# Performance work log

Measured on AMD Instinct MI355X. Metric: run time of the kernel, lower is better.

The kernel has to match this reference:

```python
"""Hybrid bidirectional encoder block (Hymba-style parallel head groups).

One trunk layer, applied with shared weights to two request groups:
  x_prompt (BATCH, SEQ, D_MODEL), p_prompt (DEPTH, BATCH, SEQ, 256)
  x_sample (DEC_BATCH, DEC_SEQ, D_MODEL), p_sample (DEPTH, DEC_BATCH, DEC_SEQ, 256)
Returns (y_prompt (BATCH, SEQ, D_MODEL), y_sample (DEC_BATCH, DEC_SEQ, D_MODEL)).

Layer:
  n  = RMSNorm(h)
  one combined input projection -> columns split among
     group A: GQA (8 q heads, 2 kv heads), per-head RMS q/k norm, 2-D axial rotary,
              bidirectional, swept in 128-query blocks
     group B: 2-D neighbourhood attention (8 heads), min(8,ROWS) x 16 clamped window,
              key/value rows gathered per query grid row, learned 2-D relative bias
  per-group output RMSNorm, concat, one output projection, residual add
  gated MLP with centred depthwise conv (width 3) on the up-projection, residual add
  per-layer input embedding: h += sigmoid(RMSNorm(h) W_g) * (p[i] W_ple)
  final RMSNorm
"""
import math
import jax, jax.numpy as jnp
from jax import lax
import numpy as np

D_MODEL = 1024
BATCH = 32
SEQ = 2048
DEPTH = 1
DEC_BATCH = 4
DEC_SEQ = 4096

HEAD_DIM = 64
N_Q_A = 8
N_KV_A = 2
GROUP_A = N_Q_A // N_KV_A
N_HEADS_B = 8
WIDTH_A = N_Q_A * HEAD_DIM
WIDTH_B = N_HEADS_B * HEAD_DIM
MIX_WIDTH = WIDTH_A + WIDTH_B
KV_WIDTH_A = N_KV_A * HEAD_DIM
IN_PROJ_WIDTH = WIDTH_A + 2 * KV_WIDTH_A + 3 * WIDTH_B
Q_BLOCK = 128
GRID_W = 64
ROPE_AXIS_DIM = HEAD_DIM // 2
ROPE_THETA = 10000.0
NA_KH = 8
NA_KW = 16
D_FF = 2816
CONV_W = 3
PLE_DIM = 256
EPS = 1e-6


def _rmsnorm(x, g):
    x32 = x.astype(jnp.float32)
    y = x32 * lax.rsqrt(jnp.mean(x32 * x32, axis=-1, keepdims=True) + EPS)
    return (y * g.astype(jnp.float32)).astype(x.dtype)


def _rope_tables(seq):
    t = jnp.arange(seq)
    row = (t // GRID_W).astype(jnp.float32)
    col = (t % GRID_W).astype(jnp.float32)
    freqs = ROPE_THETA ** (-jnp.arange(0, ROPE_AXIS_DIM, 2, dtype=jnp.float32) / ROPE_AXIS_DIM)
    ang_r = row[:, None] * freqs[None]
    ang_c = col[:, None] * freqs[None]
    return jnp.cos(ang_r), jnp.sin(ang_r), jnp.cos(ang_c), jnp.sin(ang_c)


def _rotate(x, cos, sin):
    cos = cos[None, :, None, :].astype(x.dtype)
    sin = sin[None, :, None, :].astype(x.dtype)
    x1, x2 = jnp.split(x, 2, axis=-1)
    return jnp.concatenate([x1 * cos - x2 * sin, x2 * cos + x1 * sin], axis=-1)


def _axial_rope(x, tables):
    cos_r, sin_r, cos_c, sin_c = tables
    xr, xc = x[..., :ROPE_AXIS_DIM], x[..., ROPE_AXIS_DIM:]
    return jnp.concatenate([_rotate(xr, cos_r, sin_r), _rotate(xc, cos_c, sin_c)], axis=-1)


def _gqa_blocked(q, k, v):
    b, s, _, dh = q.shape
    nb = s // Q_BLOCK
    scale = 1.0 / math.sqrt(dh)
    qb = q.reshape(b, nb, Q_BLOCK, N_KV_A, GROUP_A, dh).transpose(1, 0, 2, 3, 4, 5)

    def block(qblk):
        sc = jnp.einsum('bqkgd,bskd->bkgqs', qblk, k, preferred_element_type=jnp.float32) * scale
        p = jax.nn.softmax(sc, axis=-1).astype(v.dtype)
        return jnp.einsum('bkgqs,bskd->bqkgd', p, v)

    o = lax.map(block, qb)
    return o.transpose(1, 0, 2, 3, 4, 5).reshape(b, s, WIDTH_A)


def _neighbourhood_attention(q, k, v, rpb):
    b, s, h, dh = q.shape
    rows = s // GRID_W
    kh = min(NA_KH, rows)
    scale = 1.0 / math.sqrt(dh)
    qg = q.reshape(b, rows, GRID_W, h, dh)
    kg = k.reshape(b, rows, GRID_W, h, dh)
    vg = v.reshape(b, rows, GRID_W, h, dh)
    r_idx = jnp.arange(rows)
    r_start = jnp.clip(r_idx - kh // 2, 0, rows - kh)
    c = jnp.arange(GRID_W)
    c_start = jnp.clip(c - NA_KW // 2, 0, GRID_W - NA_KW)
    kc = c
    col_ok = (kc[None, :] >= c_start[:, None]) & (kc[None, :] < c_start[:, None] + NA_KW)
    dc_idx = jnp.clip(kc[None, :] - c[:, None] + NA_KW - 1, 0, 2 * NA_KW - 2)
    rpb_c = rpb[:, :, dc_idx].astype(jnp.float32)

    def row_fn(args):
        r, r0, q_row = args
        k_strip = lax.dynamic_slice_in_dim(kg, r0, kh, axis=1)
        v_strip = lax.dynamic_slice_in_dim(vg, r0, kh, axis=1)
        dr_idx = r0 + jnp.arange(kh) - r + NA_KH - 1
        bias = rpb_c[:, dr_idx].transpose(0, 2, 1, 3)
        sc = jnp.einsum('bqhd,bikhd->bhqik', q_row, k_strip,
                        preferred_element_type=jnp.float32) * scale + bias[None]
        sc = jnp.where(col_ok[None, None, :, None, :], sc, -jnp.inf)
        p = jax.nn.softmax(sc.reshape(b, h, GRID_W, kh * GRID_W), axis=-1)
        p = p.reshape(b, h, GRID_W, kh, GRID_W).astype(v.dtype)
        return jnp.einsum('bhqik,bikhd->bqhd', p, v_strip)

    o = lax.map(row_fn, (r_idx, r_start, qg.transpose(1, 0, 2, 3, 4)))
    return o.transpose(1, 0, 2, 3, 4).reshape(b, s, WIDTH_B)


def _dwconv_centred(u, w, bias):
    up = jnp.pad(u, ((0, 0), (1, 1), (0, 0)))
    return up[:, :-2] * w[0] + up[:, 1:-1] * w[1] + up[:, 2:] * w[2] + bias


def _trunk(x, p, attn_norm, w_in, q_norm_a, k_norm_a, rpb_b, out_norm_a, out_norm_b,
           w_out, ffn_norm, w_up, conv_w, conv_b, w_down, ple_norm, w_ple_gate, w_ple,
           final_norm):
    b, s, _ = x.shape
    tables = _rope_tables(s)
    h = x
    for i in range(DEPTH):
        n = _rmsnorm(h, attn_norm[i])
        proj = n @ w_in[i]
        splits = np.cumsum([WIDTH_A, KV_WIDTH_A, KV_WIDTH_A, WIDTH_B, WIDTH_B])
        qa, ka, va, qb, kb, vb = jnp.split(proj, splits, axis=-1)
        qa = _rmsnorm(qa.reshape(b, s, N_Q_A, HEAD_DIM), q_norm_a[i])
        ka = _rmsnorm(ka.reshape(b, s, N_KV_A, HEAD_DIM), k_norm_a[i])
        va = va.reshape(b, s, N_KV_A, HEAD_DIM)
        qa = _axial_rope(qa, tables)
        ka = _axial_rope(ka, tables)
        out_a = _gqa_blocked(qa, ka, va)
        out_b = _neighbourhood_attention(qb.reshape(b, s, N_HEADS_B, HEAD_DIM),
                                         kb.reshape(b, s, N_HEADS_B, HEAD_DIM),
                                         vb.reshape(b, s, N_HEADS_B, HEAD_DIM), rpb_b[i])
        mixed = jnp.concatenate([_rmsnorm(out_a, out_norm_a[i]),
                                 _rmsnorm(out_b, out_norm_b[i])], axis=-1)
        h = h + mixed @ w_out[i]
        n2 = _rmsnorm(h, ffn_norm[i])
        u = _dwconv_centred(n2 @ w_up[i], conv_w[i], conv_b[i])
        a, g = jnp.split(u, 2, axis=-1)
        h = h + (a * jax.nn.gelu(g, approximate=True)) @ w_down[i]
        gate = jax.nn.sigmoid(_rmsnorm(h, ple_norm[i]) @ w_ple_gate[i])
        h = h + gate * (p[i] @ w_ple[i])
    return _rmsnorm(h, final_norm)


def setup_inputs(seed: int = 0) -> dict:
    key = jax.random.key(seed)
    ks = jax.random.split(key, 24)
    f32 = jnp.float32

    def nrm(k, shape, scale):
        return jax.random.normal(k, shape, f32) * scale

    def gain(k, shape):
        return 1.0 + 0.05 * jax.random.normal(k, shape, f32)

    return {
        "x_prompt": nrm(ks[0], (BATCH, SEQ, D_MODEL), 1.0),
        "x_sample": nrm(ks[1], (DEC_BATCH, DEC_SEQ, D_MODEL), 1.0),
        "p_prompt": nrm(ks[2], (DEPTH, BATCH, SEQ, PLE_DIM), 1.0),
        "p_sample": nrm(ks[3], (DEPTH, DEC_BATCH, DEC_SEQ, PLE_DIM), 1.0),
        "attn_norm": gain(ks[4], (DEPTH, D_MODEL)),
        "w_in": nrm(ks[5], (DEPTH, D_MODEL, IN_PROJ_WIDTH), D_MODEL ** -0.5),
        "q_norm_a": gain(ks[6], (DEPTH, HEAD_DIM)),
        "k_norm_a": gain(ks[7], (DEPTH, HEAD_DIM)),
        "rpb_b": nrm(ks[8], (DEPTH, N_HEADS_B, 2 * NA_KH - 1, 2 * NA_KW - 1), 0.1),
        "out_norm_a": gain(ks[9], (DEPTH, WIDTH_A)),
        "out_norm_b": gain(ks[10], (DEPTH, WIDTH_B)),
        "w_out": nrm(ks[11], (DEPTH, MIX_WIDTH, D_MODEL), MIX_WIDTH ** -0.5),
        "ffn_norm": gain(ks[12], (DEPTH, D_MODEL)),
        "w_up": nrm(ks[13], (DEPTH, D_MODEL, 2 * D_FF), D_MODEL ** -0.5),
        "conv_w": nrm(ks[14], (DEPTH, CONV_W, 2 * D_FF), CONV_W ** -0.5),
        "conv_b": nrm(ks[15], (DEPTH, 2 * D_FF), 0.02),
        "w_down": nrm(ks[16], (DEPTH, D_FF, D_MODEL), D_FF ** -0.5),
        "ple_norm": gain(ks[17], (DEPTH, D_MODEL)),
        "w_ple_gate": nrm(ks[18], (DEPTH, D_MODEL, D_MODEL), D_MODEL ** -0.5),
        "w_ple": nrm(ks[19], (DEPTH, PLE_DIM, D_MODEL), PLE_DIM ** -0.5),
        "final_norm": gain(ks[20], (D_MODEL,)),
    }


def reference(x_prompt, x_sample, p_prompt, p_sample, attn_norm, w_in, q_norm_a, k_norm_a,
              rpb_b, out_norm_a, out_norm_b, w_out, ffn_norm, w_up, conv_w, conv_b, w_down,
              ple_norm, w_ple_gate, w_ple, final_norm):
    y_prompt = _trunk(x_prompt, p_prompt, attn_norm, w_in, q_norm_a, k_norm_a, rpb_b,
                      out_norm_a, out_norm_b, w_out, ffn_norm, w_up, conv_w, conv_b, w_down,
                      ple_norm, w_ple_gate, w_ple, final_norm)
    y_sample = _trunk(x_sample, p_sample, attn_norm, w_in, q_norm_a, k_norm_a, rpb_b,
                      out_norm_a, out_norm_b, w_out, ffn_norm, w_up, conv_w, conv_b, w_down,
                      ple_norm, w_ple_gate, w_ple, final_norm)
    return (y_prompt, y_sample)
```

## Files before the change

### kernel.hip

```cpp
#include <hip/hip_cooperative_groups.h>
#include <hip/hip_runtime.h>
#include <cstdio>
#include <cstdint>
namespace pg8 {
#define PG8_LAS __attribute__((address_space(3)))
typedef unsigned short bf16_t;
typedef short bf16x8 __attribute__((ext_vector_type(8)));
typedef float f32x4 __attribute__((ext_vector_type(4)));
typedef unsigned u32x4 __attribute__((ext_vector_type(4)));
constexpr int BM = 256, BK = 64, HALF = 128, HTB = HALF * BK * 2  , STAGE_BYTES = 8 * HTB, NXCD = 8, WGM = 8;

__host__ __device__ __forceinline__ int lds_byte(int r, int c) { const int st = (r >> 4) * 2 + (c >> 5), rr = r & 15, cc = c & 31, ob = rr * 64 + cc * 2; return st * 1024 + (ob ^ (((ob >> 9) & 1) << 5)); }
__host__ __device__ __forceinline__ void stage_rc(int b, int& R, int& C) { const int st = b / 1024, sb = b % 1024, swz = sb ^ (((sb >> 9) & 1) << 5); R = (st >> 1) * 16 + swz / 64; C = (st & 1) * 32 + (swz % 64) / 2; }
__host__ __device__ __forceinline__ int perm32(int rho) { const int n = rho >> 4, i = rho & 15; return 8 * (i >> 2) + 4 * n + (i & 3); }

struct Unit { int pm, pn; };
struct Gemm { const bf16_t* A; const bf16_t* Bt; int M, N, K; };

struct StaticOrder {
    int nM, nN, nwg, G, c;
    __host__ __device__ void init(int M, int N, int G_, int c_) { nM = M / BM; nN = N / BM; nwg = nM * nN; G = G_; c = c_; }
    __host__ __device__ bool next(int i, Unit& u) const {
        const long L = (long)i * G + c; if (L >= nwg) return false;
        int wgid = (int)L; { const int q = nwg / NXCD, r = nwg % NXCD, xcd = wgid % NXCD, off = wgid / NXCD; wgid = (xcd < r ? xcd * (q + 1) : r * (q + 1) + (xcd - r) * q) + off; }
        const int nig = WGM * nN, gid = wgid / nig, fm = gid * WGM, gsz = (nM - fm) < WGM ? (nM - fm) : WGM;
        u.pm = fm + ((wgid % nig) % gsz); u.pn = (wgid % nig) / gsz; return true;
    }
    __device__ __forceinline__ void a_ready(const Unit&) const {}
    __device__ __forceinline__ void done(const Unit&) const {}
};

__device__ __forceinline__ unsigned cvt_pk_bf16(float lo, float hi) { unsigned r; asm volatile("v_cvt_pk_bf16_f32 %0, %1, %2" : "=v"(r) : "v"(lo), "v"(hi)); return r; }
typedef float f32x2 __attribute__((ext_vector_type(2)));
__device__ __forceinline__ f32x2 gelu_pk(f32x2 v) {
    const f32x2 av = __builtin_elementwise_abs(v), d = av * 0.2316418882f + 1.0f;
    f32x2 t; t.x = __builtin_amdgcn_rcpf(d.x); t.y = __builtin_amdgcn_rcpf(d.y);
    f32x2 q = t * 0.5307027145f + (-0.7265760135f); q = q * t + 0.7107068705f; q = q * t + (-0.142248368f); q = q * t + 0.127414796f; q = q * t;
    const f32x2 s = (v * v) * (-0.72134752044f);
    f32x2 e; e.x = __builtin_amdgcn_exp2f(s.x); e.y = __builtin_amdgcn_exp2f(s.y);
    const f32x2 m = v * (q * e), r = v - m;
    f32x2 o; o.x = v.x < 0.f ? m.x : r.x; o.y = v.y < 0.f ? m.y : r.y; return o;
}

template <int ACT  > struct EpiBf16 {
    static constexpr bool PERM = true, AFTER_DRAIN = false, MIDSCALE = false; static_assert(ACT == 0 || ACT == 1, "EpiBf16: ACT is 0 (none) or 1 (gelu_pk)");
    bf16_t* O; int ldc; const float* bias; int split_cols; size_t split_stride; float scale0;
    __device__ __forceinline__ void operator()(const f32x4 (&acc)[2][2][4][2], const Unit& u, int wr, int wc, int fr, int fq) const {
        const int row0 = u.pm * BM + wr * 64 + fr; int colt = u.pn * BM; bf16_t* base = O;
        float sc = 1.f; if (split_cols) { const int t = colt / split_cols; base += (size_t)t * split_stride; colt -= t * split_cols; if (t == 0) sc = scale0; }
        const int col0 = colt + wc * 32 + 8 * fq, bcol0 = u.pn * BM + wc * 32 + 8 * fq;
        f32x4 bv[2][2];
#pragma unroll
        for (int bj = 0; bj < 2; ++bj)
#pragma unroll
            for (int n = 0; n < 2; ++n) bv[bj][n] = bias ? *(const f32x4*)(bias + bcol0 + bj * HALF + 4 * n) : (f32x4){0.f, 0.f, 0.f, 0.f};
#pragma unroll
        for (int ai = 0; ai < 2; ++ai)
#pragma unroll
            for (int m = 0; m < 4; ++m) { bf16_t* rowp = base + (size_t)(row0 + ai * HALF + m * 16) * ldc + col0;
#pragma unroll
                for (int bj = 0; bj < 2; ++bj) { f32x4 v0 = acc[ai][bj][m][0] + bv[bj][0], v1 = acc[ai][bj][m][1] + bv[bj][1];
                    if (ACT == 1) { f32x2 a = gelu_pk((f32x2){v0[0], v0[1]}), b = gelu_pk((f32x2){v0[2], v0[3]}), c = gelu_pk((f32x2){v1[0], v1[1]}), d = gelu_pk((f32x2){v1[2], v1[3]});
                        v0 = (f32x4){a.x, a.y, b.x, b.y}; v1 = (f32x4){c.x, c.y, d.x, d.y}; }
                    v0 = v0 * sc; v1 = v1 * sc; u32x4 w; w.x = cvt_pk_bf16(v0[0], v0[1]); w.y = cvt_pk_bf16(v0[2], v0[3]); w.z = cvt_pk_bf16(v1[0], v1[1]); w.w = cvt_pk_bf16(v1[2], v1[3]);
                    *(u32x4*)(rowp + bj * HALF) = w; } }
    }
};
constexpr float RMS_EPS = 1e-6f;
__device__ __forceinline__ float f32_atomic_add(float* p, float v) { return __hip_atomic_fetch_add(p, v, __ATOMIC_RELAXED, __HIP_MEMORY_SCOPE_AGENT); }
__device__ __forceinline__ float bf_lo(unsigned w) { return __uint_as_float(w << 16); }
__device__ __forceinline__ float bf_hi(unsigned w) { return __uint_as_float(w & 0xffff0000u); }
__device__ __forceinline__ float sumsq8(const f32x4& v0, const f32x4& v1) { return (v0[0] * v0[0] + v0[1] * v0[1]) + (v0[2] * v0[2] + v0[3] * v0[3]) + (v1[0] * v1[0] + v1[1] * v1[1]) + (v1[2] * v1[2] + v1[3] * v1[3]); }
__device__ __forceinline__ u32x4 pack8(const f32x4& v0, const f32x4& v1) { u32x4 w; w.x = cvt_pk_bf16(v0[0], v0[1]); w.y = cvt_pk_bf16(v0[2], v0[3]); w.z = cvt_pk_bf16(v1[0], v1[1]); w.w = cvt_pk_bf16(v1[2], v1[3]); return w; }
struct EpiBf16Rs {
    static constexpr bool PERM = true, AFTER_DRAIN = false, MIDSCALE = false;
    bf16_t* O; int ldc; const float* ssq;
    __device__ __forceinline__ void operator()(const f32x4 (&acc)[2][2][4][2], const Unit& u, int wr, int wc, int fr, int fq) const {
        const int row0 = u.pm * BM + wr * 64 + fr, col0 = u.pn * BM + wc * 32 + 8 * fq;
#pragma unroll
        for (int ai = 0; ai < 2; ++ai)
#pragma unroll
            for (int m = 0; m < 4; ++m) { const int row = row0 + ai * HALF + m * 16; bf16_t* rowp = O + (size_t)row * ldc + col0;
                const float rs = ssq ? __builtin_amdgcn_rsqf(ssq[row] * (1.0f / 1024.0f) + RMS_EPS) : 1.0f;
#pragma unroll
                for (int bj = 0; bj < 2; ++bj) *(u32x4*)(rowp + bj * HALF) = pack8(acc[ai][bj][m][0] * rs, acc[ai][bj][m][1] * rs); }
    }
};
struct EpiOutProj {
    static constexpr bool PERM = true, AFTER_DRAIN = false, MIDSCALE = true;
    const float* base0; const float* base1; int split;
    bf16_t* hb; float* ssq; const float* ssqA; const float* ssqB;
    __device__ __forceinline__ void prep(PG8_LAS unsigned char* lds, int tid, const Unit& u, int wr, int fr) const {
        const int row0 = u.pm * BM + wr * 64 + fr; PG8_LAS f32x4* slot = (PG8_LAS f32x4*)(lds + STAGE_BYTES) + tid * 2;
#pragma unroll
        for (int ai = 0; ai < 2; ++ai) { f32x4 q;
#pragma unroll
            for (int m = 0; m < 4; ++m) { const int row = row0 + ai * HALF + m * 16;
                q[m] = __builtin_amdgcn_rsqf(ssqA[row] * (1.0f / 512.0f) + RMS_EPS) * __builtin_amdgcn_sqrtf(ssqB[row] * (1.0f / 512.0f) + RMS_EPS); }
            slot[ai] = q; }
    }
    __device__ __forceinline__ void midscale(f32x4 (&acc)[2][2][4][2], PG8_LAS unsigned char* lds, int tid) const {
        const PG8_LAS f32x4* slot = (const PG8_LAS f32x4*)(lds + STAGE_BYTES) + tid * 2;
#pragma unroll
        for (int ai = 0; ai < 2; ++ai) { const f32x4 q = slot[ai];
#pragma unroll
            for (int bj = 0; bj < 2; ++bj)
#pragma unroll
                for (int m = 0; m < 4; ++m)
#pragma unroll
                    for (int n = 0; n < 2; ++n) acc[ai][bj][m][n] *= q[m]; }
    }
    __device__ __forceinline__ void operator()(const f32x4 (&acc)[2][2][4][2], const Unit& u, int wr, int wc, int fr, int fq) const {
        const int row0 = u.pm * BM + wr * 64 + fr, col0 = u.pn * BM + wc * 32 + 8 * fq;
#pragma unroll
        for (int ai = 0; ai < 2; ++ai)
#pragma unroll
            for (int m = 0; m < 4; ++m) { const int row = row0 + ai * HALF + m * 16;
                const float* bp = (row < split ? base0 + (size_t)row * 1024 : base1 + (size_t)(row - split) * 1024) + col0;
                bf16_t* hp = hb + (size_t)row * 1024 + col0; float s = 0.f;
                const float rb = __builtin_amdgcn_rsqf(ssqB[row] * (1.0f / 512.0f) + RMS_EPS);
#pragma unroll
                for (int bj = 0; bj < 2; ++bj) { const f32x4 b0 = *(const f32x4*)(bp + bj * HALF), b1 = *(const f32x4*)(bp + bj * HALF + 4);
                    const f32x4 v0 = acc[ai][bj][m][0] * rb + b0, v1 = acc[ai][bj][m][1] * rb + b1;
                    *(u32x4*)(hp + bj * HALF) = pack8(v0, v1); s += sumsq8(v0, v1); }
                s += __shfl_xor(s, 16); s += __shfl_xor(s, 32);
                if (fq == 0) f32_atomic_add(ssq + row, s); }
    }
};
struct EpiResB {
    static constexpr bool PERM = true, AFTER_DRAIN = false, MIDSCALE = false;
    const bf16_t* hin; bf16_t* hout; float* ssq;
    __device__ __forceinline__ void operator()(const f32x4 (&acc)[2][2][4][2], const Unit& u, int wr, int wc, int fr, int fq) const {
        const int row0 = u.pm * BM + wr * 64 + fr, col0 = u.pn * BM + wc * 32 + 8 * fq;
#pragma unroll
        for (int ai = 0; ai < 2; ++ai)
#pragma unroll
            for (int m = 0; m < 4; ++m) { const int row = row0 + ai * HALF + m * 16;
                const bf16_t* bp = hin + (size_t)row * 1024 + col0; bf16_t* hp = hout + (size_t)row * 1024 + col0; float s = 0.f;
#pragma unroll
                for (int bj = 0; bj < 2; ++bj) { const u32x4 bw = *(const u32x4*)(bp + bj * HALF);
                    const f32x4 v0 = acc[ai][bj][m][0] + (f32x4){bf_lo(bw.x), bf_hi(bw.x), bf_lo(bw.y), bf_hi(bw.y)}, v1 = acc[ai][bj][m][1] + (f32x4){bf_lo(bw.z), bf_hi(bw.z), bf_lo(bw.w), bf_hi(bw.w)};
                    *(u32x4*)(hp + bj * HALF) = pack8(v0, v1); s += sumsq8(v0, v1); }
                s += __shfl_xor(s, 16); s += __shfl_xor(s, 32);
                if (fq == 0) f32_atomic_add(ssq + row, s); }
    }
};
struct EpiGate {
    static constexpr bool PERM = true, AFTER_DRAIN = false, MIDSCALE = false;
    const bf16_t* hin; const bf16_t* E; bf16_t* hout; const float* ssq_in; float* ssq_out;
    __device__ __forceinline__ void operator()(const f32x4 (&acc)[2][2][4][2], const Unit& u, int wr, int wc, int fr, int fq) const {
        const int row0 = u.pm * BM + wr * 64 + fr, col0 = u.pn * BM + wc * 32 + 8 * fq;
#pragma unroll
        for (int ai = 0; ai < 2; ++ai)
#pragma unroll
            for (int m = 0; m < 4; ++m) { const int row = row0 + ai * HALF + m * 16;
                const bf16_t* bp = hin + (size_t)row * 1024 + col0; const bf16_t* ep = E + (size_t)row * 1024 + col0; bf16_t* hp = hout + (size_t)row * 1024 + col0; float s = 0.f;
                const float rs = __builtin_amdgcn_rsqf(ssq_in[row] * (1.0f / 1024.0f) + RMS_EPS) * -1.4426950408889634f;
#pragma unroll
                for (int bj = 0; bj < 2; ++bj) { const u32x4 bw = *(const u32x4*)(bp + bj * HALF), ew = *(const u32x4*)(ep + bj * HALF);
                    const f32x4 b0 = (f32x4){bf_lo(bw.x), bf_hi(bw.x), bf_lo(bw.y), bf_hi(bw.y)}, b1 = (f32x4){bf_lo(bw.z), bf_hi(bw.z), bf_lo(bw.w), bf_hi(bw.w)};
                    const f32x4 e0 = (f32x4){bf_lo(ew.x), bf_hi(ew.x), bf_lo(ew.y), bf_hi(ew.y)}, e1 = (f32x4){bf_lo(ew.z), bf_hi(ew.z), bf_lo(ew.w), bf_hi(ew.w)};
                    f32x4 v0, v1;
#pragma unroll
                    for (int k = 0; k < 4; ++k) { const float g0 = __builtin_amdgcn_rcpf(1.0f + __builtin_amdgcn_exp2f(acc[ai][bj][m][0][k] * rs)), g1 = __builtin_amdgcn_rcpf(1.0f + __builtin_amdgcn_exp2f(acc[ai][bj][m][1][k] * rs));
                        v0[k] = b0[k] + g0 * e0[k]; v1[k] = b1[k] + g1 * e1[k]; }
                    *(u32x4*)(hp + bj * HALF) = pack8(v0, v1); s += sumsq8(v0, v1); }
                s += __shfl_xor(s, 16); s += __shfl_xor(s, 32);
                if (fq == 0) f32_atomic_add(ssq_out + row, s); }
    }
};

template <class Epi, class Sched, bool ALIGN_EPI = false, bool SP2 = false>
__device__ __forceinline__ void gemm_phase(PG8_LAS unsigned char* lds, const Gemm g, const Sched& S, const Epi& E) {
    int tid = threadIdx.x; asm volatile("" : "+v"(tid));
    const int wid = __builtin_amdgcn_readfirstlane(tid >> 6), lane = tid & 63, wr = wid >> 2, wc = wid & 3, fr = lane & 15, fq = lane >> 4;
    const int K = g.K, nt = K / BK;
    unsigned voffA[2], voffB[2];
#pragma unroll
    for (int i = 0; i < 2; ++i) { int R, C; stage_rc(tid * 16 + i * 8192, R, C); const int Rb = Epi::PERM ? ((R & ~31) + perm32(R & 31)) : R;
        voffA[i] = (unsigned)(R * K + C) * 2u; voffB[i] = (unsigned)(Rb * K + C) * 2u; }
    const size_t kstep = (size_t)(BK * 2);
    const size_t hstep = (size_t)HALF * K * 2;
    const size_t tstep = 2 * hstep;
    const unsigned ldsw = (unsigned)wid * 1024u;
    const int aoff = lds_byte(wr * 64 + fr, fq * 8), boff = lds_byte(wc * 32 + fr, fq * 8);
#define PG8_SA(b, h) (((b) * 2 + (h)) * HTB)
#define PG8_SB(b, h) ((4 + (b) * 2 + (h)) * HTB)
#define PG8_STAGE(bufoff, gbase, voff) do { _Pragma("unroll") for (int _i = 0; _i < 2; ++_i) \
        __builtin_amdgcn_global_load_lds((const unsigned*)((const char*)(gbase) + (voff)[_i]), (PG8_LAS unsigned*)(lds + (bufoff) + ldsw + _i * 8192), 16, 0, 0); } while (0)
#define PG8_LDA(dst, b, h) do { _Pragma("unroll") for (int m = 0; m < 4; ++m) _Pragma("unroll") for (int k = 0; k < 2; ++k) dst[m][k] = *(const PG8_LAS bf16x8*)(lds + PG8_SA(b, h) + aoff + m * 2048 + k * 1024); } while (0)
#define PG8_LDB(dst, b, h) do { _Pragma("unroll") for (int n = 0; n < 2; ++n) _Pragma("unroll") for (int k = 0; k < 2; ++k) dst[n][k] = *(const PG8_LAS bf16x8*)(lds + PG8_SB(b, h) + boff + n * 2048 + k * 1024); } while (0)
#define PG8_MMA(ai, bj, At, Bt) do { __builtin_amdgcn_s_setprio(1); _Pragma("unroll") for (int m = 0; m < 4; ++m) _Pragma("unroll") for (int n = 0; n < 2; ++n) _Pragma("unroll") for (int k = 0; k < 2; ++k) \
        acc[ai][bj][m][n] = __builtin_amdgcn_mfma_f32_16x16x32_bf16(Bt[n][k], At[m][k], acc[ai][bj][m][n], 0, 0, 0); __builtin_amdgcn_s_setprio(0); } while (0)
#define PG8_WAIT_V(n) asm volatile("s_waitcnt vmcnt(" #n ")" ::: "memory")
#define PG8_WAIT_L(n) asm volatile("s_waitcnt lgkmcnt(" #n ")" ::: "memory")
#define PG8_BAR __builtin_amdgcn_s_barrier()
#define PG8_SCHED __builtin_amdgcn_sched_barrier(0)
    Unit cur, nxt; int ui = 0;
    if (!S.next(0, cur)) return;
    f32x4 acc[2][2][4][2];
#pragma unroll
    for (int a = 0; a < 2; ++a)
#pragma unroll
        for (int b = 0; b < 2; ++b)
#pragma unroll
            for (int m = 0; m < 4; ++m)
#pragma unroll
                for (int n = 0; n < 2; ++n) acc[a][b][m][n] = (f32x4){0.f, 0.f, 0.f, 0.f};
    bf16x8 At[4][2], B0[2][2], B1[2][2];
    const char* cA = (const char*)g.A + (size_t)cur.pm * tstep; const char* cB = (const char*)g.Bt + (size_t)cur.pn * tstep;
    S.a_ready(cur);
    if constexpr (Epi::MIDSCALE) E.prep(lds, tid, cur, wr, fr);
    if constexpr (SP2) {
        PG8_STAGE(PG8_SB(0, 0), cB, voffB); PG8_STAGE(PG8_SB(0, 1), cB + hstep, voffB); PG8_STAGE(PG8_SA(0, 0), cA, voffA); PG8_STAGE(PG8_SA(0, 1), cA + hstep, voffA);
        if (wr == 1) PG8_BAR;
        PG8_WAIT_V(2); PG8_BAR;
        PG8_STAGE(PG8_SB(1, 0), cB + kstep, voffB); PG8_STAGE(PG8_SA(1, 0), cA + kstep, voffA); PG8_STAGE(PG8_SB(1, 1), cB + hstep + kstep, voffB);
        PG8_WAIT_V(6); PG8_BAR;
    } else {
        PG8_STAGE(PG8_SB(0, 0), cB, voffB); PG8_STAGE(PG8_SA(0, 0), cA, voffA); PG8_STAGE(PG8_SB(0, 1), cB + hstep, voffB); PG8_STAGE(PG8_SA(0, 1), cA + hstep, voffA);
        if (wr == 1) PG8_BAR;
        PG8_WAIT_V(4); PG8_BAR;
        PG8_STAGE(PG8_SB(1, 0), cB + kstep, voffB); PG8_STAGE(PG8_SA(1, 0), cA + kstep, voffA); PG8_STAGE(PG8_SB(1, 1), cB + hstep + kstep, voffB);
        PG8_WAIT_V(6); PG8_BAR;
    }
    for (;;) {
        const bool has_next = S.next(ui + 1, nxt);
        const char* nA = has_next ? (const char*)g.A + (size_t)nxt.pm * tstep : cA; const char* nB = has_next ? (const char*)g.Bt + (size_t)nxt.pn * tstep : cB;
        for (int t = 0; t < nt; t += 2) {
            if constexpr (Epi::MIDSCALE) { if (t == (nt >> 1)) E.midscale(acc, lds, tid); }
            const bool last = (t == nt - 2);
            const char* a1 = cA + (size_t)(t + 1) * kstep;
            const char* a2 = last ? nA : cA + (size_t)(t + 2) * kstep; const char* b2 = last ? nB : cB + (size_t)(t + 2) * kstep;
            const char* a3 = a2 + kstep; const char* b3 = b2 + kstep;
            if (last && has_next) S.a_ready(nxt);
            if constexpr (SP2) {
            PG8_LDB(B0, 0, 0); PG8_LDB(B1, 0, 1); PG8_SCHED; PG8_LDA(At, 0, 0); PG8_STAGE(PG8_SA(1, 1), a1 + hstep, voffA);
            PG8_WAIT_V(8); PG8_WAIT_L(0); PG8_BAR; PG8_MMA(0, 0, At, B0); PG8_MMA(0, 1, At, B1); PG8_BAR; PG8_SCHED;
            PG8_LDA(At, 0, 1); PG8_STAGE(PG8_SB(0, 0), b2, voffB); PG8_STAGE(PG8_SB(0, 1), b2 + hstep, voffB); PG8_STAGE(PG8_SA(0, 0), a2, voffA);
            PG8_WAIT_V(8); PG8_WAIT_L(0); PG8_BAR; PG8_MMA(1, 0, At, B0); PG8_MMA(1, 1, At, B1); PG8_BAR; PG8_SCHED;
            PG8_LDB(B0, 1, 0); PG8_LDB(B1, 1, 1); PG8_SCHED; PG8_LDA(At, 1, 0); PG8_STAGE(PG8_SA(0, 1), a2 + hstep, voffA);
            PG8_WAIT_V(8); PG8_WAIT_L(0); PG8_BAR; PG8_MMA(0, 0, At, B0); PG8_MMA(0, 1, At, B1); PG8_BAR; PG8_SCHED;
            PG8_LDA(At, 1, 1); PG8_STAGE(PG8_SB(1, 0), b3, voffB); PG8_STAGE(PG8_SB(1, 1), b3 + hstep, voffB); PG8_STAGE(PG8_SA(1, 0), a3, voffA);
            PG8_WAIT_V(8); PG8_WAIT_L(0); PG8_BAR; PG8_MMA(1, 0, At, B0); PG8_MMA(1, 1, At, B1); PG8_BAR; PG8_SCHED;
            } else {
            PG8_LDB(B0, 0, 0); PG8_SCHED; PG8_LDA(At, 0, 0); PG8_STAGE(PG8_SA(1, 1), a1 + hstep, voffA);
            PG8_WAIT_L(8); PG8_BAR; PG8_WAIT_L(0); PG8_MMA(0, 0, At, B0); PG8_BAR; PG8_SCHED;
            PG8_LDB(B1, 0, 1); PG8_STAGE(PG8_SB(0, 0), b2, voffB);
            PG8_BAR; PG8_WAIT_L(0); PG8_MMA(0, 1, At, B1); PG8_BAR;
            PG8_LDA(At, 0, 1); PG8_STAGE(PG8_SA(0, 0), a2, voffA);
            PG8_BAR; PG8_WAIT_L(0); PG8_MMA(1, 0, At, B0); PG8_BAR; PG8_SCHED;
            PG8_STAGE(PG8_SB(0, 1), b2 + hstep, voffB);
            PG8_WAIT_V(6); PG8_BAR; PG8_MMA(1, 1, At, B1); PG8_BAR;
            PG8_LDB(B0, 1, 0); PG8_SCHED; PG8_LDA(At, 1, 0); PG8_STAGE(PG8_SA(0, 1), a2 + hstep, voffA);
            PG8_WAIT_L(8); PG8_BAR; PG8_WAIT_L(0); PG8_MMA(0, 0, At, B0); PG8_BAR; PG8_SCHED;
            PG8_LDB(B1, 1, 1); PG8_STAGE(PG8_SB(1, 0), b3, voffB);
            PG8_BAR; PG8_WAIT_L(0); PG8_MMA(0, 1, At, B1); PG8_BAR;
            PG8_LDA(At, 1, 1); PG8_STAGE(PG8_SA(1, 0), a3, voffA);
            PG8_BAR; PG8_WAIT_L(0); PG8_MMA(1, 0, At, B0); PG8_BAR; PG8_SCHED;
            PG8_STAGE(PG8_SB(1, 1), b3 + hstep, voffB);
            PG8_WAIT_V(6); PG8_BAR; PG8_MMA(1, 1, At, B1); PG8_BAR;
            }
        }
        if constexpr (ALIGN_EPI) { if (wr == 0) PG8_BAR; }
        if constexpr (!Epi::AFTER_DRAIN) { E(acc, cur, wr, wc, fr, fq); S.done(cur); }
        if (!has_next) break;
#pragma unroll
        for (int a = 0; a < 2; ++a)
#pragma unroll
            for (int b = 0; b < 2; ++b)
#pragma unroll
                for (int m = 0; m < 4; ++m)
#pragma unroll
                    for (int n = 0; n < 2; ++n) acc[a][b][m][n] = (f32x4){0.f, 0.f, 0.f, 0.f};
        cur = nxt; cA = nA; cB = nB; ++ui;
        if constexpr (Epi::MIDSCALE) E.prep(lds, tid, cur, wr, fr);
        if constexpr (ALIGN_EPI) { if (wr == 1) PG8_BAR; }
    }
    PG8_WAIT_V(0);
    if constexpr (!ALIGN_EPI) { if (wr == 0) PG8_BAR; }
    PG8_BAR;
    if constexpr (Epi::AFTER_DRAIN) { E.fused(acc, cur, wr, wc, fr, fq, lds, wid, lane); S.done(cur); }
#undef PG8_SA
#undef PG8_SB
#undef PG8_STAGE
#undef PG8_LDA
#undef PG8_LDB
#undef PG8_MMA
#undef PG8_WAIT_V
#undef PG8_WAIT_L
#undef PG8_BAR
#undef PG8_SCHED
}
}
#include <hip/hip_bf16.h>
#include <cmath>
namespace attn_body {
using bf16=__hip_bfloat16;
using bf16x8=__attribute__((ext_vector_type(8)))short;
using s16x4=__attribute__((ext_vector_type(4)))short;
using f32x16=__attribute__((ext_vector_type(16)))float;
using u32x4=__attribute__((ext_vector_type(4)))unsigned;
constexpr int D=64,PQ=2304,PO=1024;
constexpr int NW=8,QBLK=32,QB=QBLK*NW,KVBLK=64;
__device__ __forceinline__ int crow(int r,int hi){return (r&3)+8*(r>>2)+4*hi;}
#define SBAR() __builtin_amdgcn_sched_barrier(0)
__device__ __forceinline__ void cmask(f32x16&p0,f32x16&p1,int jb,int qrel,int hi){
  const float NEG=-INFINITY; int kb=64*jb+4*hi;
  #pragma unroll
  for(int r=0;r<16;++r){int kv=kb+(r&3)+8*(r>>2); if(kv>qrel)p0[r]=NEG; if(kv+32>qrel)p1[r]=NEG;}
}

constexpr int NSLOT=3, SLOTB=8192;
constexpr int LDS_K=0, LDS_V=NSLOT*SLOTB, LDS_WS=2*NSLOT*SLOTB, LDS_OST=LDS_WS+NW*64*4, LDS_BYTES=LDS_OST+NW*4096;
constexpr float C2=0.125f*1.4426950408889634f;
__device__ __forceinline__ void glds16(const void*gsrc,unsigned lds_dst){unsigned keep;
  asm volatile("s_mov_b32 %0, m0\n\ts_mov_b32 m0, %2\n\ts_nop 0\n\tglobal_load_lds_dwordx4 %1, off\n\ts_mov_b32 m0, %0":"=&s"(keep):"v"(gsrc),"s"(lds_dst):"memory");}
__device__ __forceinline__ float max3f(float a,float b,float c){float r;asm("v_max3_f32 %0, %1, %2, %3":"=v"(r):"v"(a),"v"(b),"v"(c));return r;}
__device__ __forceinline__ float max2f(float a,float b){float r;asm("v_max_f32_e32 %0, %1, %2":"=v"(r):"v"(a),"v"(b));return r;}
__device__ __forceinline__ float fadd_s(float a,float b){float r;asm("v_add_f32_e32 %0, %1, %2":"=v"(r):"v"(a),"v"(b));return r;}
__device__ __forceinline__ float fsub_s(float a,float b){float r;asm("v_sub_f32_e32 %0, %1, %2":"=v"(r):"v"(a),"v"(b));return r;}
typedef float f32x2_t __attribute__((ext_vector_type(2))); typedef __bf16 bf16x2_t __attribute__((ext_vector_type(2)));
__device__ __forceinline__ unsigned cvtpk_s(float lo,float hi){f32x2_t v={lo,hi};bf16x2_t b=__builtin_convertvector(v,bf16x2_t);return __builtin_bit_cast(unsigned,b);}
#define WAIT_BAR(N) asm volatile("s_waitcnt vmcnt(" #N ") lgkmcnt(0)\n\ts_barrier":::"memory")

__device__ __forceinline__ void qkt(f32x16&p0,f32x16&p1,const char*Kslot,const bf16x8*qr,const f32x16&negm,int r32,int hi){
  const char*kb=Kslot+hi*1024+r32*16;
  #pragma unroll
  for(int d0=0;d0<4;++d0){
    const bf16x8 b0=*reinterpret_cast<const bf16x8*>(kb+d0*2048);
    const bf16x8 b1=*reinterpret_cast<const bf16x8*>(kb+d0*2048+512);
    if(d0==0){p0=__builtin_amdgcn_mfma_f32_32x32x16_bf16(b0,qr[0],negm,0,0,0);p1=__builtin_amdgcn_mfma_f32_32x32x16_bf16(b1,qr[0],negm,0,0,0);}
    else{p0=__builtin_amdgcn_mfma_f32_32x32x16_bf16(b0,qr[d0],p0,0,0,0);p1=__builtin_amdgcn_mfma_f32_32x32x16_bf16(b1,qr[d0],p1,0,0,0);}}
}
typedef __attribute__((address_space(3))) const char* lds_cptr;
typedef short v4i16_t __attribute__((ext_vector_type(4)));
__device__ __forceinline__ void kload8(bf16x8*kf,lds_cptr kp){
  kf[0]=*(const __attribute__((address_space(3))) bf16x8*)(kp);      kf[1]=*(const __attribute__((address_space(3))) bf16x8*)(kp+512);
  kf[2]=*(const __attribute__((address_space(3))) bf16x8*)(kp+2048); kf[3]=*(const __attribute__((address_space(3))) bf16x8*)(kp+2560);
  kf[4]=*(const __attribute__((address_space(3))) bf16x8*)(kp+4096); kf[5]=*(const __attribute__((address_space(3))) bf16x8*)(kp+4608);
  kf[6]=*(const __attribute__((address_space(3))) bf16x8*)(kp+6144); kf[7]=*(const __attribute__((address_space(3))) bf16x8*)(kp+6656);
}
__device__ __forceinline__ void kload2(bf16x8*kf,lds_cptr kp,int j){ kf[2*j]=*(const __attribute__((address_space(3))) bf16x8*)(kp+j*2048); kf[2*j+1]=*(const __attribute__((address_space(3))) bf16x8*)(kp+j*2048+512); }
__device__ __forceinline__ s16x4 vtr(lds_cptr p){ return __builtin_bit_cast(s16x4,__builtin_amdgcn_ds_read_tr16_b64_v4i16((__attribute__((address_space(3))) v4i16_t*)p)); }
__device__ __forceinline__ float rowmax(const f32x16&p0,const f32x16&p1){
  float a=max3f(p0[0],p0[1],p1[0]),b=max3f(p0[2],p0[3],p1[1]);a=max3f(a,p1[2],p1[3]);
  #pragma unroll
  for(int r=4;r<16;r+=4){a=max3f(a,p0[r],p0[r+1]);b=max3f(b,p0[r+2],p0[r+3]);a=max3f(a,p1[r],p1[r+1]);b=max3f(b,p1[r+2],p1[r+3]);}
  const float m=max2f(a,b);
  auto rr=__builtin_amdgcn_permlane32_swap(__float_as_uint(m),__float_as_uint(m),false,false);
  return max2f(__uint_as_float(rr[0]),__uint_as_float(rr[1]));
}
__device__ __forceinline__ void pv(f32x16*o,int vb,bf16x8 pa0,bf16x8 pa1,bf16x8 pa2,bf16x8 pa3){
  #pragma unroll
  for(int d0=0;d0<2;++d0){s16x4 lo[4],hi[4];
    #pragma unroll
    for(int ks=0;ks<4;++ks){
      asm volatile("ds_read_b64_tr_b16 %0,%1 offset:%c2":"=&v"(lo[ks]):"v"(vb),"i"(d0*4096+ks*1024):"memory");
      asm volatile("ds_read_b64_tr_b16 %0,%1 offset:%c2":"=&v"(hi[ks]):"v"(vb),"i"(d0*4096+ks*1024+512):"memory");}
    asm volatile("s_waitcnt lgkmcnt(0)":::"memory");SBAR();
    #define PK(k) (bf16x8){lo[k][0],lo[k][1],lo[k][2],lo[k][3],hi[k][0],hi[k][1],hi[k][2],hi[k][3]}
    o[d0]=__builtin_amdgcn_mfma_f32_32x32x16_bf16(pa0,PK(0),o[d0],0,0,0);
    o[d0]=__builtin_amdgcn_mfma_f32_32x32x16_bf16(pa1,PK(1),o[d0],0,0,0);
    o[d0]=__builtin_amdgcn_mfma_f32_32x32x16_bf16(pa2,PK(2),o[d0],0,0,0);
    o[d0]=__builtin_amdgcn_mfma_f32_32x32x16_bf16(pa3,PK(3),o[d0],0,0,0);
    #undef PK
  }
}

#ifndef ATTN_STORE16
#define ATTN_STORE16(p,v) (*(u32x4*)(p)=(v))
#endif
template<int THRL> __device__ __forceinline__ void attn_unit(long rowbase,int NT,int h,int kvh,int qb,const bf16*Q,const bf16*__restrict__ K,const bf16*__restrict__ V,bf16*O,float*ssq,char*shm){
  int tid=threadIdx.x; asm volatile("":"+v"(tid)); const int lane=tid&63,r32=lane&31,hi=lane>>5; const int wid=__builtin_amdgcn_readfirstlane(tid>>6);
  const int q0=qb*QB;
  const bf16*Qw=Q+(rowbase+q0+wid*QBLK)*PQ+h*D;
  const bf16*Kh=K+rowbase*PQ+kvh*D,*Vh=V+rowbase*PQ+kvh*D;
  const unsigned lds0=(unsigned)(uintptr_t)shm;
  float*wsf=(float*)(shm+LDS_WS)+wid*64;
  const bf16*ksrc=Kh+(long)lane*PQ+wid*8;
  const bf16*vsrc=Vh+(long)(16*(wid&3)+(lane>>2))*PQ+(wid>>2)*32+(lane&3)*8;
  const unsigned kdst=lds0+LDS_K+wid*1024, vdst=lds0+LDS_V+wid*1024;
  #define DMA_K(t,slot) glds16(ksrc+(long)(t)*KVBLK*PQ,(unsigned)__builtin_amdgcn_readfirstlane(kdst+(slot)))
  #define DMA_V(t,slot) glds16(vsrc+(long)(t)*KVBLK*PQ,(unsigned)__builtin_amdgcn_readfirstlane(vdst+(slot)))
  const int vb0=(int)(lds0+LDS_V)+((lane>>4)&1)*32+(lane&3)*8+(4*hi+((lane&15)>>2))*64;
  const char*Kbase=shm+LDS_K; bf16x8 kf[8];
  const lds_cptr shm3=(lds_cptr)shm; const lds_cptr kp0=shm3+LDS_K+hi*1024+r32*16; const lds_cptr vp0=shm3+LDS_V+((lane>>4)&1)*32+(lane&3)*8+(4*hi+((lane&15)>>2))*64;
  DMA_K(0,0);DMA_V(0,0);DMA_K(1,SLOTB);
  bf16x8 qr[4];
  #pragma unroll
  for(int d0=0;d0<4;++d0)qr[d0]=*reinterpret_cast<const bf16x8*>(&Qw[(long)r32*PQ+d0*16+hi*8]);
  float mhat=0.f,l_reg=0.f;f32x16 o[2];o[0]=f32x16{};o[1]=f32x16{};f32x16 negm=f32x16{};asm volatile("":"+v"(negm));
  const int qrel=wid*QBLK+r32;
  #define CMASK(P0,P1,t) do{int jb_=(t)-(NT-4); (void)jb_;(void)qrel;}while(0)
  bool resc=false;
  #define START(P0,P1) do{ const float rm=rowmax(P0,P1); resc=false; \
    { const float dl=rm; mhat=fadd_s(mhat,dl); \
      _Pragma("unroll") for(int r=0;r<16;++r){P0[r]=fsub_s(P0[r],dl);P1[r]=fsub_s(P1[r],dl);} \
      _Pragma("unroll") for(int r=0;r<16;++r)negm[r]=-mhat; asm volatile("":"+v"(negm)); } \
    _Pragma("unroll") for(int r=0;r<16;++r)P0[r]=__builtin_amdgcn_exp2f(P0[r]); }while(0)
  #define RESC() do{ if(resc){ asm volatile("s_waitcnt lgkmcnt(0)":::"memory"); \
      _Pragma("unroll") for(int d_=0;d_<2;++d_) _Pragma("unroll") for(int r=0;r<16;++r)o[d_][r]*=wsf[crow(r,hi)]; } }while(0)
  f32x16 pA0,pA1,pB0,pB1;
  int sl_prev=0,sl_cur=0,sl_next=SLOTB;
  #define ROT() do{sl_prev=sl_cur;sl_cur=sl_next;sl_next=(sl_next==(NSLOT-1)*SLOTB)?0:sl_next+SLOTB;}while(0)
  DMA_K(2,2*SLOTB);
  WAIT_BAR(3);
  qkt(pA0,pA1,Kbase,qr,negm,r32,hi);asm volatile("s_nop 15\n\ts_nop 7":"+v"(pA0),"+v"(pA1));CMASK(pA0,pA1,0);
  START(pA0,pA1);
  _Pragma("unroll") for(int r=0;r<16;++r)pA1[r]=__builtin_amdgcn_exp2f(pA1[r]);
  WAIT_BAR(0);
  DMA_K(3,0);DMA_V(1,SLOTB);
  ROT();
  kload8(kf,kp0+sl_cur);
  WAIT_BAR(2);
  s16x4 vlo[8],vhi[8]; u32x4 pw0,pw1,pw2,pw3;
  #define PKW(P,B) cvtpk_s(P[B],P[B+1])
  #define PAF(k) __builtin_bit_cast(bf16x8,pw##k)
  #define VFR(i) (bf16x8){vlo[i][0],vlo[i][1],vlo[i][2],vlo[i][3],vhi[i][0],vhi[i][1],vhi[i][2],vhi[i][3]}
  #define PIN(x) asm volatile("":"+v"(x))
  #define MX3(a,b,c) __builtin_fmaxf(__builtin_fmaxf((a),(b)),(c))
  #define GAPA(MF,A0,A1,A2,A3,W0,W1,PW) do{ MF; sacc+=A0; sacc+=A1; sacc+=A2; sacc+=A3; PIN(sacc); W0; W1; PIN(PW); SBAR(); }while(0)
  #define EX(v) __builtin_amdgcn_exp2f(v)
  #define GAPB(MF,X,B) do{ MF; X[B]=EX(X[B]); X[B+1]=EX(X[B+1]); X[B+2]=EX(X[B+2]); X[B+3]=EX(X[B+3]); PIN(X); SBAR(); }while(0)
  #define VRD(i) do{ vlo[i]=vtr(vp_+(((i)>>2)*4096+((i)&3)*1024)); vhi[i]=vtr(vp_+(((i)>>2)*4096+((i)&3)*1024+512)); }while(0)
  #define KRD(G,j) do{ if(G){ kload2(kf,kp0+sl_next,j); SBAR(); } }while(0)
  #define STEP(C0,C1,P0,P1,t,GK,GV,GL) do{ SBAR(); \
    const lds_cptr vp_=vp0+sl_prev; \
    VRD(0); SBAR(); float sacc=(P0[0]+P0[1]); \
    GAPA(C0=__builtin_amdgcn_mfma_f32_32x32x16_bf16(kf[0],qr[0],negm,0,0,0), P0[2],P0[3],P0[4],P0[5],     pw0[0]=PKW(P0,0), pw0[1]=PKW(P0,2), pw0); \
    VRD(4); SBAR(); GAPA(C1=__builtin_amdgcn_mfma_f32_32x32x16_bf16(kf[1],qr[0],negm,0,0,0), P0[6],P0[7],P0[8],P0[9],     pw0[2]=PKW(P0,4), pw0[3]=PKW(P0,6), pw0); \
    VRD(1); SBAR(); GAPA(C0=__builtin_amdgcn_mfma_f32_32x32x16_bf16(kf[2],qr[1],C0,0,0,0),   P0[10],P0[11],P0[12],P0[13], pw1[0]=PKW(P0,8), pw1[1]=PKW(P0,10), pw1); \
    VRD(5); SBAR(); GAPA(C1=__builtin_amdgcn_mfma_f32_32x32x16_bf16(kf[3],qr[1],C1,0,0,0),   P0[14],P0[15],P1[0],P1[1],   pw1[2]=PKW(P0,12),pw1[3]=PKW(P0,14), pw1); \
    VRD(2); SBAR(); GAPA(C0=__builtin_amdgcn_mfma_f32_32x32x16_bf16(kf[4],qr[2],C0,0,0,0),   P1[2],P1[3],P1[4],P1[5],     pw2[0]=PKW(P1,0), pw2[1]=PKW(P1,2), pw2); \
    VRD(6); SBAR(); GAPA(C1=__builtin_amdgcn_mfma_f32_32x32x16_bf16(kf[5],qr[2],C1,0,0,0),   P1[6],P1[7],P1[8],P1[9],     pw2[2]=PKW(P1,4), pw2[3]=PKW(P1,6), pw2); \
    VRD(3); SBAR(); GAPA(C0=__builtin_amdgcn_mfma_f32_32x32x16_bf16(kf[6],qr[3],C0,0,0,0),   P1[10],P1[11],P1[12],P1[13], pw3[0]=PKW(P1,8), pw3[1]=PKW(P1,10), pw3); \
    VRD(7); SBAR(); GAPA(C1=__builtin_amdgcn_mfma_f32_32x32x16_bf16(kf[7],qr[3],C1,0,0,0),   P1[14],P1[15],0.f,0.f,       pw3[2]=PKW(P1,12),pw3[3]=PKW(P1,14), pw3); \
    l_reg+=sacc; \
    if(GK){DMA_K((t)+3,sl_cur);} if(GV){DMA_V((t)+1,sl_next);} \
    CMASK(C0,C1,t); \
    { float a=MX3(C0[0],C0[1],C1[0]),b=MX3(C0[2],C0[3],C1[1]); a=MX3(a,C1[2],C1[3]); \
      _Pragma("unroll") for(int r=4;r<16;r+=4){a=MX3(a,C0[r],C0[r+1]);b=MX3(b,C0[r+2],C0[r+3]);a=MX3(a,C1[r],C1[r+1]);b=MX3(b,C1[r+2],C1[r+3]);} \
      float rm=__builtin_fmaxf(a,b); { auto rr=__builtin_amdgcn_permlane32_swap(__float_as_uint(rm),__float_as_uint(rm),false,false); rm=__builtin_fmaxf(__uint_as_float(rr[0]),__uint_as_float(rr[1])); } \
      resc=false; \
      if(__builtin_expect(__any(rm>(float)THRL),0)){ const float dl=__builtin_fmaxf(rm,0.f); mhat+=dl; \
        _Pragma("unroll") for(int r=0;r<16;++r){C0[r]-=dl;C1[r]-=dl;} \
        _Pragma("unroll") for(int r=0;r<16;++r)negm[r]=-mhat; asm volatile("":"+v"(negm)); \
        const float f=__builtin_amdgcn_exp2f(-dl); l_reg*=f; if(hi==0)wsf[r32]=f; resc=true; } } \
    SBAR(); \
    GAPB(o[0]=__builtin_amdgcn_mfma_f32_32x32x16_bf16(PAF(0),VFR(0),o[0],0,0,0), C0,0); \
    GAPB(o[1]=__builtin_amdgcn_mfma_f32_32x32x16_bf16(PAF(0),VFR(4),o[1],0,0,0), C0,4); \
    KRD(GL,0); GAPB(o[0]=__builtin_amdgcn_mfma_f32_32x32x16_bf16(PAF(1),VFR(1),o[0],0,0,0), C0,8); \
    KRD(GL,1); GAPB(o[1]=__builtin_amdgcn_mfma_f32_32x32x16_bf16(PAF(1),VFR(5),o[1],0,0,0), C0,12); \
    KRD(GL,2); GAPB(o[0]=__builtin_amdgcn_mfma_f32_32x32x16_bf16(PAF(2),VFR(2),o[0],0,0,0), C1,0); \
    KRD(GL,3); GAPB(o[1]=__builtin_amdgcn_mfma_f32_32x32x16_bf16(PAF(2),VFR(6),o[1],0,0,0), C1,4); \
    GAPB(o[0]=__builtin_amdgcn_mfma_f32_32x32x16_bf16(PAF(3),VFR(3),o[0],0,0,0), C1,8); \
    GAPB(o[1]=__builtin_amdgcn_mfma_f32_32x32x16_bf16(PAF(3),VFR(7),o[1],0,0,0), C1,12); \
    }while(0)
  int t=1;
  #undef CMASK
  #define CMASK(P0,P1,t) do{}while(0)
  for(;t+5<NT;t+=2){
    STEP(pB0,pB1,pA0,pA1,t,true,true,true);     WAIT_BAR(2); RESC(); ROT();
    STEP(pA0,pA1,pB0,pB1,t+1,true,true,true);   WAIT_BAR(2); RESC(); ROT();
  }
  #undef CMASK
  #define CMASK(P0,P1,t) do{int jb_=(t)-(NT-4); (void)jb_;(void)qrel;}while(0)
  #define ENDW(tt) do{ if((tt)+3<NT){WAIT_BAR(2);} else if((tt)+2<NT){WAIT_BAR(1);} else {WAIT_BAR(0);} }while(0)
  for(;t+1<NT;t+=2){
    STEP(pB0,pB1,pA0,pA1,t,(t+3<NT),(t+1<NT),(t+1<NT));       ENDW(t);   RESC(); ROT();
    STEP(pA0,pA1,pB0,pB1,t+1,(t+4<NT),(t+2<NT),(t+2<NT));     ENDW(t+1); RESC(); ROT();
  }
  STEP(pB0,pB1,pA0,pA1,NT-1,false,false,false); RESC();
  { float sacc=pB0[0]+pB0[1]; _Pragma("unroll") for(int r=2;r<16;++r)sacc+=pB0[r]; _Pragma("unroll") for(int r=0;r<16;++r)sacc+=pB1[r]; l_reg+=sacc;
    pw0=(u32x4){PKW(pB0,0),PKW(pB0,2),PKW(pB0,4),PKW(pB0,6)};pw1=(u32x4){PKW(pB0,8),PKW(pB0,10),PKW(pB0,12),PKW(pB0,14)};pw2=(u32x4){PKW(pB1,0),PKW(pB1,2),PKW(pB1,4),PKW(pB1,6)};pw3=(u32x4){PKW(pB1,8),PKW(pB1,10),PKW(pB1,12),PKW(pB1,14)};
    SBAR(); pv(o,vb0+sl_cur,PAF(0),PAF(1),PAF(2),PAF(3)); }
  #undef PKW
  #undef PAF
  #undef VFR
  #undef PIN
  #undef MX3
  #undef GAPA
  #undef GAPB
  #undef EX
  #undef VRD
  #undef KRD
  #undef STEP
  #undef ENDW
  {auto rr=__builtin_amdgcn_permlane32_swap(__float_as_uint(l_reg),__float_as_uint(l_reg),false,false);l_reg=__uint_as_float(rr[0])+__uint_as_float(rr[1]);}
  if(hi==0)wsf[32+r32]=l_reg;asm volatile("s_waitcnt lgkmcnt(0)":::"memory");
  float rli[16];
  #pragma unroll
  for(int r=0;r<16;++r)rli[r]=__builtin_amdgcn_rcpf(wsf[32+crow(r,hi)]);
  bf16*Ow=O+(rowbase+q0+wid*QBLK)*PO+h*D;
  { bf16*stg=(bf16*)(shm+LDS_OST)+wid*2048;
    #pragma unroll
    for(int r=0;r<16;++r){const int orow=crow(r,hi);
      #pragma unroll
      for(int d0=0;d0<2;++d0)stg[orow*64+d0*32+r32]=__float2bfloat16(o[d0][r]*rli[r]);}
    asm volatile("s_waitcnt lgkmcnt(0)":::"memory");
    #pragma unroll
    for(int i=0;i<4;++i){const int row=i*8+(lane>>3),ch=lane&7; const u32x4 v=*(const u32x4*)(stg+row*64+ch*8); ATTN_STORE16(Ow+(long)row*PO+ch*8,v);
      float ss=0.f; _Pragma("unroll") for(int e=0;e<4;++e){const float lo=__uint_as_float(v[e]<<16),hh=__uint_as_float(v[e]&0xffff0000u); ss+=lo*lo+hh*hh;}
      ss+=__shfl_xor(ss,1);ss+=__shfl_xor(ss,2);ss+=__shfl_xor(ss,4); if(ch==0)__hip_atomic_fetch_add(ssq+(rowbase+q0+wid*QBLK+row),ss,__ATOMIC_RELAXED,__HIP_MEMORY_SCOPE_AGENT);} }
  asm volatile("s_waitcnt lgkmcnt(0)\n\ts_barrier":::"memory");
  #undef DMA_K
  #undef DMA_V
  #undef CMASK
  #undef START
  #undef RESC
  #undef ROT
}
constexpr int ATTN_LDS_BYTES=LDS_BYTES;
#undef SBAR
#undef WAIT_BAR
}
namespace na_body {
using attn_body::bf16x8; using attn_body::s16x4; using attn_body::f32x16; using attn_body::u32x4;
#define NA_LAS __attribute__((address_space(3)))
constexpr int PQ = 2304, PO = 1024;
constexpr int COL_QB = 768, COL_KB = 1280, COL_VB = 1792, COL_OB = 512;
constexpr int T_GUARD = 48, T_FLOATS = T_GUARD + 15 * 32 + 48;
__device__ __forceinline__ int crow(int r, int hi) { return (r & 3) + 8 * (r >> 2) + 4 * hi; }
__device__ __forceinline__ unsigned cvtpk(float lo, float hi) { return attn_body::cvtpk_s(lo, hi); }

__device__ __forceinline__ void na_unit(const unsigned short* __restrict__ PROJ, unsigned short* __restrict__ O, long rowbase, int rows, int r, int h,
                                        NA_LAS unsigned char* wl, unsigned wl_addr, const NA_LAS float* T, NA_LAS float* wsf, float* ssq) {
    int tid_ = threadIdx.x; asm volatile("" : "+v"(tid_)); const int lane = tid_ & 63, r32 = lane & 31, hi = lane >> 5;
    const int r0 = min(max(r - 4, 0), rows - 8);
    const long qrow0 = rowbase + (long)r * 64;
    const unsigned short* qbase = PROJ + (qrow0 + r32) * PQ + COL_QB + h * 64 + hi * 8;
    bf16x8 qr[2][4];
#pragma unroll
    for (int qb2 = 0; qb2 < 2; ++qb2)
#pragma unroll
        for (int d0 = 0; d0 < 4; ++d0) qr[qb2][d0] = *(const bf16x8*)(qbase + (long)qb2 * 32 * PQ + d0 * 16);
    float mrun[2] = {-1e30f, -1e30f}, lrun[2] = {0.f, 0.f};
    f32x16 o[2][2];
#pragma unroll
    for (int a = 0; a < 2; ++a)
#pragma unroll
        for (int b = 0; b < 2; ++b) o[a][b] = f32x16{};
    const int lrow = lane >> 3, lc = lane & 7;
    const int vb = (int)wl_addr + 8192 + ((lane >> 4) & 1) * 32 + (lane & 3) * 8 + (4 * hi + ((lane & 15) >> 2)) * 64;
    for (int i = 0; i < 8; ++i) {
        const unsigned short* kb = PROJ + (rowbase + (long)(r0 + i) * 64 + lrow) * PQ + COL_KB + h * 64 + lc * 8;
        u32x4 kreg[8], vreg[8];
#pragma unroll
        for (int j = 0; j < 8; ++j) { kreg[j] = *(const u32x4*)(kb + (long)j * 8 * PQ); vreg[j] = *(const u32x4*)(kb + (COL_VB - COL_KB) + (long)j * 8 * PQ); }
#pragma unroll
        for (int j = 0; j < 8; ++j) { const int row = j * 8 + lrow;
            *(NA_LAS u32x4*)(wl + lc * 1024 + row * 16) = kreg[j];
            *(NA_LAS u32x4*)(wl + 8192 + (lc >> 2) * 4096 + (row >> 4) * 1024 + (row & 15) * 64 + (lc & 3) * 16) = vreg[j]; }
        bf16x8 kf[8];
#pragma unroll
        for (int d0 = 0; d0 < 4; ++d0) { kf[2 * d0] = *(const NA_LAS bf16x8*)(wl + (2 * d0 + hi) * 1024 + r32 * 16); kf[2 * d0 + 1] = *(const NA_LAS bf16x8*)(wl + (2 * d0 + hi) * 1024 + 512 + r32 * 16); }
        const int dr = r0 + i - r + 7;
#pragma unroll
        for (int qb2 = 0; qb2 < 2; ++qb2) {
            f32x16 p0 = f32x16{}, p1 = f32x16{};
#pragma unroll
            for (int d0 = 0; d0 < 4; ++d0) { p0 = __builtin_amdgcn_mfma_f32_32x32x16_bf16(kf[2 * d0], qr[qb2][d0], p0, 0, 0, 0); p1 = __builtin_amdgcn_mfma_f32_32x32x16_bf16(kf[2 * d0 + 1], qr[qb2][d0], p1, 0, 0, 0); }
            const int c = qb2 * 32 + r32, c0 = min(max(c - 8, 0), 48);
            const NA_LAS float* tb = T + dr * 32 + 15 - c + 4 * hi;
            const int kofs = 4 * hi - c0;
            float rm = -1e30f;
#pragma unroll
            for (int rr = 0; rr < 16; ++rr) { const int kc = (rr & 3) + 8 * (rr >> 2);
                const float s0 = ((unsigned)(kc + kofs) < 16u) ? p0[rr] + tb[kc] : -1e30f;
                const float s1 = ((unsigned)(kc + 32 + kofs) < 16u) ? p1[rr] + tb[kc + 32] : -1e30f;
                p0[rr] = s0; p1[rr] = s1; rm = fmaxf(rm, fmaxf(s0, s1)); }
            rm = fmaxf(rm, __shfl_xor(rm, 32));
            const float mn = fmaxf(mrun[qb2], rm), alpha = __builtin_amdgcn_exp2f(mrun[qb2] - mn);
            mrun[qb2] = mn;
            float sum = 0.f;
#pragma unroll
            for (int rr = 0; rr < 16; ++rr) { p0[rr] = __builtin_amdgcn_exp2f(p0[rr] - mn); p1[rr] = __builtin_amdgcn_exp2f(p1[rr] - mn); sum += p0[rr] + p1[rr]; }
            lrun[qb2] = lrun[qb2] * alpha + sum;
            if (__any(alpha != 1.0f)) {
                if (hi == 0) wsf[r32] = alpha;
#pragma unroll
                for (int rr = 0; rr < 16; ++rr) { const float a = wsf[crow(rr, hi)]; o[qb2][0][rr] *= a; o[qb2][1][rr] *= a; }
            }
            u32x4 pw0, pw1, pw2, pw3;
            pw0 = (u32x4){cvtpk(p0[0], p0[1]), cvtpk(p0[2], p0[3]), cvtpk(p0[4], p0[5]), cvtpk(p0[6], p0[7])};
            pw1 = (u32x4){cvtpk(p0[8], p0[9]), cvtpk(p0[10], p0[11]), cvtpk(p0[12], p0[13]), cvtpk(p0[14], p0[15])};
            pw2 = (u32x4){cvtpk(p1[0], p1[1]), cvtpk(p1[2], p1[3]), cvtpk(p1[4], p1[5]), cvtpk(p1[6], p1[7])};
            pw3 = (u32x4){cvtpk(p1[8], p1[9]), cvtpk(p1[10], p1[11]), cvtpk(p1[12], p1[13]), cvtpk(p1[14], p1[15])};
            attn_body::pv(o[qb2], vb, __builtin_bit_cast(bf16x8, pw0), __builtin_bit_cast(bf16x8, pw1), __builtin_bit_cast(bf16x8, pw2), __builtin_bit_cast(bf16x8, pw3));
        }
    }
#pragma unroll
    for (int qb2 = 0; qb2 < 2; ++qb2) {
        const float l = lrun[qb2] + __shfl_xor(lrun[qb2], 32);
        if (hi == 0) wsf[r32] = __builtin_amdgcn_rcpf(l);
        NA_LAS unsigned short* stg = (NA_LAS unsigned short*)(wl + qb2 * 4096);
#pragma unroll
        for (int rr = 0; rr < 16; ++rr) { const int orow = crow(rr, hi); const float rl = wsf[orow];
#pragma unroll
            for (int d0 = 0; d0 < 2; ++d0) stg[orow * 64 + d0 * 32 + r32] = (unsigned short)(cvtpk(o[qb2][d0][rr] * rl, 0.f) & 0xffffu); }
        unsigned short* Ow = O + (qrow0 + qb2 * 32) * PO + COL_OB + h * 64;
#pragma unroll
        for (int k = 0; k < 4; ++k) { const int row = k * 8 + (lane >> 3), ch = lane & 7; const u32x4 v = *(const NA_LAS u32x4*)(stg + row * 64 + ch * 8); *(u32x4*)(Ow + (long)row * PO + ch * 8) = v;
            float ss = 0.f;
#pragma unroll
            for (int e = 0; e < 4; ++e) { const float lo = __uint_as_float(v[e] << 16), hh = __uint_as_float(v[e] & 0xffff0000u); ss += lo * lo + hh * hh; }
            ss += __shfl_xor(ss, 1); ss += __shfl_xor(ss, 2); ss += __shfl_xor(ss, 4); if (ch == 0) __hip_atomic_fetch_add(ssq + (qrow0 + qb2 * 32 + row), ss, __ATOMIC_RELAXED, __HIP_MEMORY_SCOPE_AGENT); }
    }
}
}
namespace cg = cooperative_groups;
constexpr int NWAVES = 8;
constexpr int DM = 1024, M_PROMPT = 32 * 2048, S_PROMPT = 2048, M_SAMPLE = 4 * 4096, S_SAMPLE = 4096, M_ALL = M_PROMPT + M_SAMPLE;
constexpr int NPROJ = 2304, DFF = 2816, NUP = 2 * DFF, PLE = 256;
constexpr int FFN_CHUNKS = 4, M_CHUNK = M_ALL / FFN_CHUNKS;
constexpr float C2 = 0.125f * 1.4426950408889634f;
constexpr float LOG2E = 1.4426950408889634f;
constexpr size_t MiB = 1u << 20;
constexpr size_t WS_SSQ2 = 0, WS_SSQ3 = 384 * 1024, WS_SSQ4 = 768 * 1024, WS_SSQA = 1152 * 1024, WS_SSQB = 1536 * 1024, WS_ROPE = 1984 * 1024;
constexpr size_t WS_WIN = 2 * MiB, WS_WOUT = 7 * MiB, WS_WUP = 9 * MiB, WS_WDOWN = 20 * MiB, WS_WGATE = 26 * MiB, WS_WPLE = 28 * MiB;
constexpr size_t WS_PROJ = 32 * MiB;
constexpr size_t WS_XNO = 392 * MiB;
constexpr size_t WS_U = 32 * MiB;
constexpr size_t WS_ACT = 252 * MiB;
constexpr size_t WS_H2B = 32 * MiB;
constexpr size_t WS_H3B = 392 * MiB;
constexpr size_t WS_E = 192 * MiB;
constexpr size_t WS_H1B = 824 * MiB;
constexpr size_t WS_PB = 984 * MiB;
constexpr size_t WS_END = 1024 * MiB;
static_assert(WS_PROJ + (size_t)M_ALL * NPROJ * 2 <= WS_XNO && WS_XNO + (size_t)M_ALL * DM * 2 <= WS_H1B && WS_U + (size_t)M_CHUNK * NUP * 2 <= WS_ACT && WS_ACT + (size_t)M_ALL * DFF * 2 <= WS_H1B, "d_ws map");
static_assert(WS_H1B + (size_t)M_ALL * DM * 2 <= WS_PB && WS_PB + (size_t)M_ALL * PLE * 2 <= WS_END && WS_H2B + (size_t)M_ALL * DM * 2 <= WS_E && WS_E + (size_t)M_ALL * DM * 2 <= WS_H1B, "d_ws map 2");
static_assert(WS_WIN + (size_t)NPROJ * DM * 2 <= WS_WOUT && WS_WUP + (size_t)NUP * DM * 2 <= WS_WDOWN && WS_WDOWN + (size_t)DM * DFF * 2 <= WS_WGATE, "weight map");
constexpr int RING_BYTES = 131072;
constexpr int NA_T_OFF = RING_BYTES, NA_T_BYTES = na_body::T_FLOATS * 4, NA_WSF_OFF = NA_T_OFF + NWAVES * NA_T_BYTES, LDS_BYTES = NA_WSF_OFF + NWAVES * 256;
static_assert(LDS_BYTES <= 163840 && attn_body::ATTN_LDS_BYTES <= RING_BYTES, "LDS map");

#define LAS __attribute__((address_space(3)))
typedef unsigned short bf16;
typedef unsigned v4u __attribute__((ext_vector_type(4)));
typedef unsigned v2u __attribute__((ext_vector_type(2)));
typedef float f32x4 __attribute__((ext_vector_type(4)));
__device__ __forceinline__ unsigned pk2(float lo, float hi) { return pg8::cvt_pk_bf16(lo, hi); }
__device__ __forceinline__ float bflo(unsigned w) { return __uint_as_float(w << 16); }
__device__ __forceinline__ float bfhi(unsigned w) { return __uint_as_float(w & 0xffff0000u); }
__device__ __forceinline__ float wave_sum(float v) {
#pragma unroll
    for (int o = 1; o < 64; o <<= 1) v += __shfl_xor(v, o);
    return v;
}
__device__ __forceinline__ void p0_transpose_item(const float* W, int K, int N, bf16* WT, LAS float* scr, int item, int lane, const float* gain, const float* gain_hi, int ksplit, int nlo, int nhi, float nscale) {
    const int nblk = N / 32, kb = item / nblk, nb = item % nblk, k0 = 64 * kb, n0 = 32 * nb;
#pragma unroll 8
    for (int i = 0; i < 32; ++i) { const int kk = 2 * i + (lane >> 5); float w = W[(size_t)(k0 + kk) * N + n0 + (lane & 31)]; if (gain) w *= (k0 < ksplit ? gain[k0 + kk] : gain_hi[k0 + kk - ksplit]); scr[kk * 33 + (lane & 31)] = w; }
    asm volatile("s_waitcnt lgkmcnt(0)" ::: "memory");
    const int c = lane & 7;
#pragma unroll
    for (int j = 0; j < 4; ++j) { const int n = (lane >> 3) + 8 * j; const LAS float* s = scr + (8 * c) * 33 + n; const float ns = (n0 + n >= nlo && n0 + n < nhi) ? nscale : 1.0f;
        v4u o; o.x = pk2(s[0 * 33] * ns, s[1 * 33] * ns); o.y = pk2(s[2 * 33] * ns, s[3 * 33] * ns); o.z = pk2(s[4 * 33] * ns, s[5 * 33] * ns); o.w = pk2(s[6 * 33] * ns, s[7 * 33] * ns);
        *(v4u*)(WT + (size_t)(n0 + n) * K + k0 + 8 * c) = o; }
    asm volatile("s_waitcnt lgkmcnt(0)" ::: "memory");
}
__device__ __forceinline__ void sincos_cw(float a, float& s, float& c) {
    const float k = rintf(a * 0.636619772367581343f);
    float r = fmaf(-k, 1.5703125f, a); r = fmaf(-k, 4.837512969970703125e-4f, r); r = fmaf(-k, 7.54978995489188216e-8f, r);
    const float r2 = r * r;
    const float sp = r + r * r2 * (-1.6666667163e-01f + r2 * (8.3333337680e-03f + r2 * (-1.9841270114e-04f + r2 * 2.7557314297e-06f)));
    const float cp = 1.0f + r2 * (-0.5f + r2 * (4.1666667908e-02f + r2 * (-1.3888889225e-03f + r2 * (2.4801587642e-05f + r2 * -2.7557314297e-07f))));
    const int q = (int)k & 3;
    s = (q == 0) ? sp : (q == 1) ? cp : (q == 2) ? -sp : -cp;
    c = (q == 0) ? cp : (q == 1) ? -sp : (q == 2) ? -cp : sp;
}

typedef const __attribute__((address_space(4))) unsigned char* kptr_t;
struct Args { const float* in[21]; float* out; unsigned char* ws; };

__global__ void __launch_bounds__(NWAVES * 64, 2) hymba_fwd(Args args) {
    extern __shared__ __attribute__((aligned(16))) unsigned char lds[];
    cg::grid_group grid = cg::this_grid();
    LAS unsigned char* const L = (LAS unsigned char*)lds;
    const int wave = __builtin_amdgcn_readfirstlane(threadIdx.x >> 6);
    const int G = gridDim.x, bx = blockIdx.x, vcu = (G % 8 == 0) ? (bx % 8) * (G / 8) + bx / 8 : bx;
    const int gw = vcu * NWAVES + wave, NGW = G * NWAVES;
#define PHASE_PTRS() int tid = threadIdx.x; asm volatile("" : "+v"(tid)); const int lane = tid & 63; (void)lane; kptr_t kp = (kptr_t)__builtin_amdgcn_kernarg_segment_ptr(); asm volatile("" : "+s"(kp)); unsigned char* const ws = (unsigned char*)KLD(22); float* const out = (float*)KLD(21); (void)out; \
    float* const ssq2 = (float*)(ws + WS_SSQ2); float* const ssq3 = (float*)(ws + WS_SSQ3); float* const ssq4 = (float*)(ws + WS_SSQ4); float* const ssqA = (float*)(ws + WS_SSQA); float* const ssqB = (float*)(ws + WS_SSQB); (void)ssqA; (void)ssqB; float* const rope = (float*)(ws + WS_ROPE); (void)ssq2; (void)ssq3; (void)ssq4; (void)rope; \
    bf16* const PROJ = (bf16*)(ws + WS_PROJ); bf16* const XNO = (bf16*)(ws + WS_XNO); (void)PROJ; (void)XNO;
#define KLD(i) (*(const __attribute__((address_space(4))) unsigned long long*)(kp + 8 * (i)))
#define KIN(i) ((const float*)KLD(i))

    {
        PHASE_PTRS();
        const float* const x_prompt = KIN(0); const float* const x_sample = KIN(1); const float* const p_prompt = KIN(2); const float* const p_sample = KIN(3);
        bf16* const Win_t = (bf16*)(ws + WS_WIN); bf16* const Wout_t = (bf16*)(ws + WS_WOUT); bf16* const Wup_t = (bf16*)(ws + WS_WUP); bf16* const Wdown_t = (bf16*)(ws + WS_WDOWN);
        bf16* const Wgate_t = (bf16*)(ws + WS_WGATE); bf16* const Wple_t = (bf16*)(ws + WS_WPLE); bf16* const PB = (bf16*)(ws + WS_PB);
        LAS float* scr = (LAS float*)(L + wave * 16384);
        constexpr int I_IN = (DM / 64) * (NPROJ / 32), I_OUT = (DM / 64) * (DM / 32), I_UP = (DM / 64) * (NUP / 32), I_DOWN = (DFF / 64) * (DM / 32), I_GATE = I_OUT, I_PLE = (PLE / 64) * (DM / 32);
        constexpr int NITEMS = I_IN + I_OUT + I_UP + I_DOWN + I_GATE + I_PLE;
        for (int it = gw; it < NITEMS; it += NGW) {
            int r = it;
            if (r < I_IN) { p0_transpose_item(KIN(5), DM, NPROJ, Win_t, scr, r, lane, nullptr, nullptr, 0, na_body::COL_QB, na_body::COL_KB, C2); continue; } r -= I_IN;
            if (r < I_OUT) { p0_transpose_item(KIN(11), DM, DM, Wout_t, scr, r, lane, KIN(9), KIN(10), 512, 0, 0, 1.f); continue; } r -= I_OUT;
            if (r < I_UP) { p0_transpose_item(KIN(13), DM, NUP, Wup_t, scr, r, lane, KIN(12), nullptr, 1 << 30, 0, 0, 1.f); continue; } r -= I_UP;
            if (r < I_DOWN) { p0_transpose_item(KIN(16), DFF, DM, Wdown_t, scr, r, lane, nullptr, nullptr, 0, 0, 0, 1.f); continue; } r -= I_DOWN;
            if (r < I_GATE) { p0_transpose_item(KIN(18), DM, DM, Wgate_t, scr, r, lane, KIN(17), nullptr, 1 << 30, 0, 0, 1.f); continue; } r -= I_GATE;
            p0_transpose_item(KIN(19), PLE, DM, Wple_t, scr, r, lane, nullptr, nullptr, 0, 0, 0, 1.f);
        }
        const float* gain = KIN(4);
        for (int m = gw; m < M_ALL; m += NGW) {
            const float* xrow = (m < M_PROMPT) ? x_prompt + (size_t)m * DM : x_sample + (size_t)(m - M_PROMPT) * DM;
            const f32x4* xr = (const f32x4*)xrow + lane;
            f32x4 v[4]; float s = 0.f;
#pragma unroll
            for (int j = 0; j < 4; ++j) { v[j] = xr[64 * j]; s += (v[j].x * v[j].x + v[j].y * v[j].y) + (v[j].z * v[j].z + v[j].w * v[j].w); }
            const float rs = __builtin_amdgcn_rsqf(wave_sum(s) * (1.f / DM) + 1e-6f);
            unsigned long long* o8 = (unsigned long long*)(XNO + (size_t)m * DM) + lane;
#pragma unroll
            for (int j = 0; j < 4; ++j) { const f32x4 g = ((const f32x4*)gain)[lane + 64 * j];
                o8[64 * j] = (unsigned long long)pk2(v[j].x * rs * g.x, v[j].y * rs * g.y) | ((unsigned long long)pk2(v[j].z * rs * g.z, v[j].w * rs * g.w) << 32); }
            const float* prow = (m < M_PROMPT) ? p_prompt + (size_t)m * PLE : p_sample + (size_t)(m - M_PROMPT) * PLE;
            const f32x4 pv = ((const f32x4*)prow)[lane];
            ((unsigned long long*)(PB + (size_t)m * PLE))[lane] = (unsigned long long)pk2(pv.x, pv.y) | ((unsigned long long)pk2(pv.z, pv.w) << 32);
        }
        for (int e = bx * (NWAVES * 64) + tid; e < M_ALL; e += G * NWAVES * 64) { ssq2[e] = 0.f; ssq3[e] = 0.f; ssq4[e] = 0.f; ssqA[e] = 0.f; ssqB[e] = 0.f; }
        for (int e = bx * (NWAVES * 64) + tid; e < 1024; e += G * NWAVES * 64) { const int pos = e >> 4, i = e & 15;
            const float freq = exp2f(-(float)i * (13.287712379549449f / 16.0f)); float s, c; sincos_cw((float)pos * freq, s, c); rope[e] = c; rope[1024 + e] = s; }
    }
    grid.sync();

    {
        PHASE_PTRS(); bf16* const Win_t = (bf16*)(ws + WS_WIN);
        pg8::Gemm g{XNO, Win_t, M_ALL, NPROJ, DM}; pg8::StaticOrder S; S.init(M_ALL, NPROJ, G, bx);
        pg8::EpiBf16Rs E{PROJ, NPROJ, nullptr};
        pg8::gemm_phase<pg8::EpiBf16Rs, pg8::StaticOrder, true, true>(L, g, S, E);
    }
    grid.sync();

    {
        PHASE_PTRS();
        const float* qn = KIN(6); const float* kn = KIN(7);
        const int a = lane & 7;
        const long NIT = (long)M_ALL * 10 / 8;
        for (long it = gw; it < NIT; it += NGW) {
            const long item = it * 8 + (lane >> 3); const int m = (int)(item / 10), j = (int)(item % 10);
            const int t = (m < M_PROMPT) ? (m & (S_PROMPT - 1)) : (m & (S_SAMPLE - 1));
            bf16* p = PROJ + (size_t)m * NPROJ + j * 64 + a * 8;
            const v4u raw = *(const v4u*)p;
            float v[8] = {bflo(raw.x), bfhi(raw.x), bflo(raw.y), bfhi(raw.y), bflo(raw.z), bfhi(raw.z), bflo(raw.w), bfhi(raw.w)};
            float ss = 0.f;
#pragma unroll
            for (int i = 0; i < 8; ++i) ss += v[i] * v[i];
            ss += __shfl_xor(ss, 1); ss += __shfl_xor(ss, 2); ss += __shfl_xor(ss, 4);
            const float rs = __builtin_amdgcn_rsqf(ss * (1.f / 64.f) + 1e-6f);
            const float* gn = (j < 8 ? qn : kn) + a * 8;
            const int pos = (a < 4) ? (t >> 6) : (t & 63);
            const float* ct = rope + pos * 16 + (a & 1) * 8;
            const float sc = (j < 8) ? C2 : 1.0f;
            float o[8];
#pragma unroll
            for (int i = 0; i < 8; ++i) { const float y = v[i] * rs * gn[i]; const float py = __shfl_xor(y, 2); const float cs = ct[i], sn = ct[1024 + i];
                o[i] = ((a & 2) == 0 ? y * cs - py * sn : y * cs + py * sn) * sc; }
            v4u w; w.x = pk2(o[0], o[1]); w.y = pk2(o[2], o[3]); w.z = pk2(o[4], o[5]); w.w = pk2(o[6], o[7]);
            *(v4u*)p = w;
        }
    }
    grid.sync();

    {
        PHASE_PTRS();
        const attn_body::bf16* Q = (const attn_body::bf16*)PROJ; const attn_body::bf16* K = Q + 512; const attn_body::bf16* V = Q + 640; attn_body::bf16* Ob = (attn_body::bf16*)XNO;
        for (int pair = vcu; pair < 256; pair += G) { const int b = pair >> 3, h = pair & 7;
            for (int qb = 0; qb < 8; ++qb) attn_body::attn_unit<8>((long)b * S_PROMPT, S_PROMPT / 64, h, h >> 2, qb, Q, K, V, Ob, ssqA, (char*)lds); }
        for (int su = vcu; su < 256; su += G) { const int pair = su >> 3, b = pair >> 3, h = pair & 7;
            for (int k = 0; k < 2; ++k) attn_body::attn_unit<8>((long)M_PROMPT + (long)b * S_SAMPLE, S_SAMPLE / 64, h, h >> 2, (su & 7) * 2 + k, Q, K, V, Ob, ssqA, (char*)lds); }
        __syncthreads();
        LAS float* Tb = (LAS float*)(L + NA_T_OFF + wave * NA_T_BYTES);
        LAS float* wsf = (LAS float*)(L + NA_WSF_OFF + wave * 256);
        for (int e = lane; e < na_body::T_FLOATS; e += 64) Tb[e] = 0.f;
        { const float* rpb = KIN(8) + wave * 15 * 31;
          for (int e = lane; e < 15 * 31; e += 64) { const int dr = e / 31, dc = e % 31; Tb[na_body::T_GUARD + dr * 32 + dc] = rpb[e] * LOG2E; } }
        LAS unsigned char* wl = L + wave * 16384;
        const unsigned wl_addr = (unsigned)(uintptr_t)(lds + wave * 16384);
        for (int bu = vcu; bu < 1280; bu += G) {
            long rowbase; int rows, r;
            if (bu < 1024) { rowbase = (long)(bu >> 5) * S_PROMPT; rows = 32; r = bu & 31; } else { const int s = bu - 1024; rowbase = (long)M_PROMPT + (long)(s >> 6) * S_SAMPLE; rows = 64; r = s & 63; }
            na_body::na_unit(PROJ, XNO, rowbase, rows, r, wave, wl, wl_addr, Tb + na_body::T_GUARD, wsf, ssqB);
        }
    }
    grid.sync();

    {
        PHASE_PTRS(); bf16* const Wout_t = (bf16*)(ws + WS_WOUT); bf16* const H1B = (bf16*)(ws + WS_H1B); const float* const x_prompt = KIN(0); const float* const x_sample = KIN(1);
        pg8::Gemm g{XNO, Wout_t, M_ALL, DM, DM}; pg8::StaticOrder S; S.init(M_ALL, DM, G, bx);
        pg8::EpiOutProj E{x_prompt, x_sample, M_PROMPT, H1B, ssq2, ssqA, ssqB};
        pg8::gemm_phase<pg8::EpiOutProj, pg8::StaticOrder, true, true>(L, g, S, E);
    }
    grid.sync();

    for (int ch = 0; ch < FFN_CHUNKS; ++ch) {
        const int crow0 = ch * M_CHUNK;
        {
            PHASE_PTRS(); bf16* const Wup_t = (bf16*)(ws + WS_WUP); bf16* const H1B = (bf16*)(ws + WS_H1B); bf16* const U = (bf16*)(ws + WS_U);
            pg8::Gemm g{H1B + (size_t)crow0 * DM, Wup_t, M_CHUNK, NUP, DM}; pg8::StaticOrder S; S.init(M_CHUNK, NUP, G, bx);
            pg8::EpiBf16Rs E{U, NUP, ssq2 + crow0};
            pg8::gemm_phase<pg8::EpiBf16Rs, pg8::StaticOrder, true, true>(L, g, S, E);
        }
        grid.sync();
        {
            PHASE_PTRS(); const bf16* const U = (const bf16*)(ws + WS_U); bf16* const ACT = (bf16*)(ws + WS_ACT);
            const float* cw = KIN(14); const float* cb = KIN(15);
            constexpr int RG = 16, NCH = DFF / 8, NITEM = (M_CHUNK / RG) * NCH;
            for (int item = bx * (NWAVES * 64) + tid; item < NITEM; item += G * NWAVES * 64) {
                const int rg = item / NCH, c8 = (item % NCH) * 8; const int lm0 = rg * RG, m0 = crow0 + lm0;
                const int S_len = (m0 < M_PROMPT) ? S_PROMPT : S_SAMPLE; const int t0 = m0 & (S_len - 1);
                float wa[3][8], wg[3][8], ba[8], bg[8];
#pragma unroll
                for (int k = 0; k < 3; ++k)
#pragma unroll
                    for (int q = 0; q < 2; ++q) { const f32x4 a4 = *(const f32x4*)(cw + (size_t)k * NUP + c8 + 4 * q), g4 = *(const f32x4*)(cw + (size_t)k * NUP + DFF + c8 + 4 * q);
                        wa[k][4 * q] = a4.x; wa[k][4 * q + 1] = a4.y; wa[k][4 * q + 2] = a4.z; wa[k][4 * q + 3] = a4.w; wg[k][4 * q] = g4.x; wg[k][4 * q + 1] = g4.y; wg[k][4 * q + 2] = g4.z; wg[k][4 * q + 3] = g4.w; }
#pragma unroll
                for (int q = 0; q < 2; ++q) { const f32x4 a4 = *(const f32x4*)(cb + c8 + 4 * q), g4 = *(const f32x4*)(cb + DFF + c8 + 4 * q);
                    ba[4 * q] = a4.x; ba[4 * q + 1] = a4.y; ba[4 * q + 2] = a4.z; ba[4 * q + 3] = a4.w; bg[4 * q] = g4.x; bg[4 * q + 1] = g4.y; bg[4 * q + 2] = g4.z; bg[4 * q + 3] = g4.w; }
                const bf16* up = U + (size_t)lm0 * NUP + c8;
                v4u pa = (v4u){0u, 0u, 0u, 0u}, pg = pa, ca, cgv, na, ng;
                if (t0 != 0) { pa = *(const v4u*)(up - NUP); pg = *(const v4u*)(up - NUP + DFF); }
                ca = *(const v4u*)up; cgv = *(const v4u*)(up + DFF);
#pragma unroll 4
                for (int rr = 0; rr < RG; ++rr) {
                    const bool has_next = (rr < RG - 1) || (t0 + RG < S_len);
                    if (has_next) { na = *(const v4u*)(up + (size_t)(rr + 1) * NUP); ng = *(const v4u*)(up + (size_t)(rr + 1) * NUP + DFF); } else { na = (v4u){0u, 0u, 0u, 0u}; ng = na; }
                    v4u w;
#pragma unroll
                    for (int q = 0; q < 4; ++q) {
                        const float a_lo = wa[0][2 * q] * bflo(pa[q]) + wa[1][2 * q] * bflo(ca[q]) + wa[2][2 * q] * bflo(na[q]) + ba[2 * q];
                        const float a_hi = wa[0][2 * q + 1] * bfhi(pa[q]) + wa[1][2 * q + 1] * bfhi(ca[q]) + wa[2][2 * q + 1] * bfhi(na[q]) + ba[2 * q + 1];
                        const float g_lo = wg[0][2 * q] * bflo(pg[q]) + wg[1][2 * q] * bflo(cgv[q]) + wg[2][2 * q] * bflo(ng[q]) + bg[2 * q];
                        const float g_hi = wg[0][2 * q + 1] * bfhi(pg[q]) + wg[1][2 * q + 1] * bfhi(cgv[q]) + wg[2][2 * q + 1] * bfhi(ng[q]) + bg[2 * q + 1];
                        const float z_lo = -2.302208198f * (g_lo + 0.044715f * g_lo * g_lo * g_lo), z_hi = -2.302208198f * (g_hi + 0.044715f * g_hi * g_hi * g_hi);
                        const float ge_lo = g_lo * __builtin_amdgcn_rcpf(1.0f + __builtin_amdgcn_exp2f(z_lo)), ge_hi = g_hi * __builtin_amdgcn_rcpf(1.0f + __builtin_amdgcn_exp2f(z_hi));
                        w[q] = pk2(a_lo * ge_lo, a_hi * ge_hi);
                    }
                    *(v4u*)(ACT + (size_t)(m0 + rr) * DFF + c8) = w;
                    pa = ca; pg = cgv; ca = na; cgv = ng;
                }
            }
        }
        grid.sync();
    }

    {
        PHASE_PTRS(); bf16* const ACT = (bf16*)(ws + WS_ACT); bf16* const Wdown_t = (bf16*)(ws + WS_WDOWN); bf16* const H2B = (bf16*)(ws + WS_H2B); bf16* const H1B = (bf16*)(ws + WS_H1B);
        pg8::Gemm g{ACT, Wdown_t, M_ALL, DM, DFF}; pg8::StaticOrder S; S.init(M_ALL, DM, G, bx);
        pg8::EpiResB E{H1B, H2B, ssq3};
        pg8::gemm_phase<pg8::EpiResB, pg8::StaticOrder, true, true>(L, g, S, E);
    }
    grid.sync();

    {
        PHASE_PTRS(); bf16* const PB = (bf16*)(ws + WS_PB); bf16* const Wple_t = (bf16*)(ws + WS_WPLE); bf16* const EB = (bf16*)(ws + WS_E);
        pg8::Gemm g{PB, Wple_t, M_ALL, DM, PLE}; pg8::StaticOrder S; S.init(M_ALL, DM, G, bx);
        pg8::EpiBf16Rs E{EB, DM, nullptr};
        pg8::gemm_phase<pg8::EpiBf16Rs, pg8::StaticOrder, true, true>(L, g, S, E);
    }
    grid.sync();

    {
        PHASE_PTRS(); bf16* const H2B = (bf16*)(ws + WS_H2B); bf16* const Wgate_t = (bf16*)(ws + WS_WGATE); bf16* const EB = (bf16*)(ws + WS_E); bf16* const H3B = (bf16*)(ws + WS_H3B);
        pg8::Gemm g{H2B, Wgate_t, M_ALL, DM, DM}; pg8::StaticOrder S; S.init(M_ALL, DM, G, bx);
        pg8::EpiGate E{H2B, EB, H3B, ssq3, ssq4};
        pg8::gemm_phase<pg8::EpiGate, pg8::StaticOrder, true, true>(L, g, S, E);
    }
    grid.sync();

    {
        PHASE_PTRS();
        const f32x4* fg = (const f32x4*)KIN(20) + lane;
        const f32x4 g0 = fg[0], g1 = fg[64], g2 = fg[128], g3 = fg[192];
        const bf16* const H3B = (const bf16*)(ws + WS_H3B);
        for (int m = gw; m < M_ALL; m += NGW) {
            f32x4* xr = (f32x4*)(out + (size_t)m * DM) + lane;
            const v2u* hr = (const v2u*)(H3B + (size_t)m * DM) + lane;
            const v2u h0 = hr[0], h1 = hr[64], h2 = hr[128], h3 = hr[192];
            const float rs = __builtin_amdgcn_rsqf(ssq4[m] * (1.f / DM) + 1e-6f);
            xr[0] = (f32x4){bflo(h0.x), bfhi(h0.x), bflo(h0.y), bfhi(h0.y)} * rs * g0; xr[64] = (f32x4){bflo(h1.x), bfhi(h1.x), bflo(h1.y), bfhi(h1.y)} * rs * g1;
            xr[128] = (f32x4){bflo(h2.x), bfhi(h2.x), bflo(h2.y), bfhi(h2.y)} * rs * g2; xr[192] = (f32x4){bflo(h3.x), bfhi(h3.x), bflo(h3.y), bfhi(h3.y)} * rs * g3;
        }
    }
}

extern "C" void kernel_launch(void* const* d_in, const int* in_sizes, int n_in, void* d_out, int out_size, void* d_ws, size_t ws_size, hipStream_t stream) {
    static int grid = 0;
    if (grid == 0) {
        if (n_in != 21 || in_sizes[0] != M_PROMPT * DM || out_size != M_ALL * DM || ws_size < WS_END) { fprintf(stderr, "kernel_launch: unexpected shapes (n_in %d, in0 %d, out %d, ws %zu); nothing launched\n", n_in, n_in > 0 ? in_sizes[0] : -1, out_size, ws_size); grid = -1; return; }
        int dev = 0, cus = 0, per_cu = 0;
        if (hipGetDevice(&dev) != hipSuccess || hipDeviceGetAttribute(&cus, hipDeviceAttributeMultiprocessorCount, dev) != hipSuccess) { grid = -1; return; }
        if (hipFuncSetAttribute((const void*)hymba_fwd, hipFuncAttributeMaxDynamicSharedMemorySize, LDS_BYTES) != hipSuccess) { fprintf(stderr, "kernel_launch: hipFuncSetAttribute failed\n"); grid = -1; return; }
        if (hipOccupancyMaxActiveBlocksPerMultiprocessor(&per_cu, (const void*)hymba_fwd, NWAVES * 64, LDS_BYTES) != hipSuccess || per_cu < 1) { fprintf(stderr, "kernel_launch: occupancy query says %d blocks per CU\n", per_cu); (void)hipGetLastError(); }
        grid = cus;
    }
    if (grid < 0) return;
    Args a{};
    for (int i = 0; i < 21; ++i) a.in[i] = (const float*)d_in[i];
    a.out = (float*)d_out; a.ws = (unsigned char*)d_ws;
    void* kargs[] = {&a};
    const hipError_t e = hipLaunchCooperativeKernel((const void*)hymba_fwd, dim3(grid), dim3(NWAVES * 64), kargs, LDS_BYTES, stream);
    if (e != hipSuccess) fprintf(stderr, "kernel_launch: cooperative launch failed: %s (grid %d)\n", hipGetErrorString(e), grid);
}
```

Before: 3.932 ms.

## Fuse depthwise conv and gated GELU into the up-projection GEMM epilogue

```diff
diff --git a/kernel.hip b/kernel.hip
--- a/kernel.hip
+++ b/kernel.hip
@@ -15,7 +15,7 @@
 __host__ __device__ __forceinline__ int perm32(int rho) { const int n = rho >> 4, i = rho & 15; return 8 * (i >> 2) + 4 * n + (i & 3); }
 
 struct Unit { int pm, pn; };
-struct Gemm { const bf16_t* A; const bf16_t* Bt; int M, N, K; };
+struct Gemm { const bf16_t* A; const bf16_t* Bt; int M, N, K; size_t a_tstep; };
 
 struct StaticOrder {
     int nM, nN, nwg, G, c;
@@ -43,7 +43,7 @@
 }
 
 template <int ACT  > struct EpiBf16 {
-    static constexpr bool PERM = true, AFTER_DRAIN = false, MIDSCALE = false; static_assert(ACT == 0 || ACT == 1, "EpiBf16: ACT is 0 (none) or 1 (gelu_pk)");
+    static constexpr bool PERM = true, AFTER_DRAIN = false, MIDSCALE = false, FULL = false; static_assert(ACT == 0 || ACT == 1, "EpiBf16: ACT is 0 (none) or 1 (gelu_pk)");
     bf16_t* O; int ldc; const float* bias; int split_cols; size_t split_stride; float scale0;
     __device__ __forceinline__ void operator()(const f32x4 (&acc)[2][2][4][2], const Unit& u, int wr, int wc, int fr, int fq) const {
         const int row0 = u.pm * BM + wr * 64 + fr; int colt = u.pn * BM; bf16_t* base = O;
@@ -67,13 +67,14 @@
     }
 };
 constexpr float RMS_EPS = 1e-6f;
+typedef unsigned u32x2 __attribute__((ext_vector_type(2)));
 __device__ __forceinline__ float f32_atomic_add(float* p, float v) { return __hip_atomic_fetch_add(p, v, __ATOMIC_RELAXED, __HIP_MEMORY_SCOPE_AGENT); }
 __device__ __forceinline__ float bf_lo(unsigned w) { return __uint_as_float(w << 16); }
 __device__ __forceinline__ float bf_hi(unsigned w) { return __uint_as_float(w & 0xffff0000u); }
 __device__ __forceinline__ float sumsq8(const f32x4& v0, const f32x4& v1) { return (v0[0] * v0[0] + v0[1] * v0[1]) + (v0[2] * v0[2] + v0[3] * v0[3]) + (v1[0] * v1[0] + v1[1] * v1[1]) + (v1[2] * v1[2] + v1[3] * v1[3]); }
 __device__ __forceinline__ u32x4 pack8(const f32x4& v0, const f32x4& v1) { u32x4 w; w.x = cvt_pk_bf16(v0[0], v0[1]); w.y = cvt_pk_bf16(v0[2], v0[3]); w.z = cvt_pk_bf16(v1[0], v1[1]); w.w = cvt_pk_bf16(v1[2], v1[3]); return w; }
 struct EpiBf16Rs {
-    static constexpr bool PERM = true, AFTER_DRAIN = false, MIDSCALE = false;
+    static constexpr bool PERM = true, AFTER_DRAIN = false, MIDSCALE = false, FULL = false;
     bf16_t* O; int ldc; const float* ssq;
     __device__ __forceinline__ void operator()(const f32x4 (&acc)[2][2][4][2], const Unit& u, int wr, int wc, int fr, int fq) const {
         const int row0 = u.pm * BM + wr * 64 + fr, col0 = u.pn * BM + wc * 32 + 8 * fq;
@@ -87,7 +88,7 @@
     }
 };
 struct EpiOutProj {
-    static constexpr bool PERM = true, AFTER_DRAIN = false, MIDSCALE = true;
+    static constexpr bool PERM = true, AFTER_DRAIN = false, MIDSCALE = true, FULL = false;
     const float* base0; const float* base1; int split;
     bf16_t* hb; float* ssq; const float* ssqA; const float* ssqB;
     __device__ __forceinline__ void prep(PG8_LAS unsigned char* lds, int tid, const Unit& u, int wr, int fr) const {
@@ -128,7 +129,7 @@
     }
 };
 struct EpiResB {
-    static constexpr bool PERM = true, AFTER_DRAIN = false, MIDSCALE = false;
+    static constexpr bool PERM = true, AFTER_DRAIN = false, MIDSCALE = false, FULL = false;
     const bf16_t* hin; bf16_t* hout; float* ssq;
     __device__ __forceinline__ void operator()(const f32x4 (&acc)[2][2][4][2], const Unit& u, int wr, int wc, int fr, int fq) const {
         const int row0 = u.pm * BM + wr * 64 + fr, col0 = u.pn * BM + wc * 32 + 8 * fq;
@@ -146,7 +147,7 @@
     }
 };
 struct EpiGate {
-    static constexpr bool PERM = true, AFTER_DRAIN = false, MIDSCALE = false;
+    static constexpr bool PERM = true, AFTER_DRAIN = false, MIDSCALE = false, FULL = false;
     const bf16_t* hin; const bf16_t* E; bf16_t* hout; const float* ssq_in; float* ssq_out;
     __device__ __forceinline__ void operator()(const f32x4 (&acc)[2][2][4][2], const Unit& u, int wr, int wc, int fr, int fq) const {
         const int row0 = u.pm * BM + wr * 64 + fr, col0 = u.pn * BM + wc * 32 + 8 * fq;
@@ -167,6 +168,79 @@
                     *(u32x4*)(hp + bj * HALF) = pack8(v0, v1); s += sumsq8(v0, v1); }
                 s += __shfl_xor(s, 16); s += __shfl_xor(s, 32);
                 if (fq == 0) f32_atomic_add(ssq_out + row, s); }
+    }
+};
+
+#define PG8_DPPF(oldv, srcv, ctrl, bc) __builtin_bit_cast(float, __builtin_amdgcn_update_dpp(__builtin_bit_cast(int, (float)(oldv)), __builtin_bit_cast(int, (float)(srcv)), (ctrl), 0xf, 0xf, (bc)))
+struct EpiConvGate {
+    static constexpr bool PERM = true, AFTER_DRAIN = false, MIDSCALE = false, FULL = true;
+    bf16_t* ACT; const float* ssq; const float* cw; const float* cb; int Mrows; int dff;
+    __device__ __forceinline__ void full(f32x4 (&acc)[2][2][4][2], const Unit& u, int wr_, int wc_, int fr_, int fq_, PG8_LAS unsigned char* lds, int tid_) const {
+        int tid = tid_; asm volatile("" : "+v"(tid));
+        const int wid = __builtin_amdgcn_readfirstlane(tid >> 6), lane = tid & 63, wr = wid >> 2, wc = wid & 3, fr = lane & 15, fq = lane >> 4; (void)wr_; (void)wc_; (void)fr_; (void)fq_;
+        const int gbase = u.pm * 254 - 1, rbase = wr * 64 + fr, col = wc * 32 + 8 * fq, cbase = u.pn * HALF + col;
+        const unsigned voff = (unsigned)cbase * 4u;
+        PG8_LAS float* X = (PG8_LAS float*)(lds + STAGE_BYTES);
+#pragma unroll
+        for (int ai = 0; ai < 2; ++ai)
+#pragma unroll
+            for (int m = 0; m < 4; ++m) { const int g = gbase + rbase + ai * HALF + m * 16; const int gc = g < 0 ? 0 : (g >= Mrows ? Mrows - 1 : g);
+                const float rs = __builtin_amdgcn_rsqf(ssq[gc] * (1.0f / 1024.0f) + RMS_EPS);
+#pragma unroll
+                for (int bj = 0; bj < 2; ++bj)
+#pragma unroll
+                    for (int n = 0; n < 2; ++n) { acc[ai][bj][m][n] *= rs; asm volatile("" : "+v"(acc[ai][bj][m][n])); }
+                __builtin_amdgcn_sched_barrier(0); }
+        if (tid < 64) *(PG8_LAS f32x4*)(X + 8 * 256 + tid * 4) = (f32x4){0.f, 0.f, 0.f, 0.f};
+        if (fr == 0) {
+#pragma unroll
+            for (int ai = 0; ai < 2; ++ai)
+#pragma unroll
+                for (int bj = 0; bj < 2; ++bj)
+#pragma unroll
+                    for (int n = 0; n < 2; ++n) *(PG8_LAS f32x4*)(X + ((2 * ai + wr) * 2 + 0) * 256 + bj * HALF + col + 4 * n) = acc[ai][bj][0][n]; }
+        if (fr == 15) {
+#pragma unroll
+            for (int ai = 0; ai < 2; ++ai)
+#pragma unroll
+                for (int bj = 0; bj < 2; ++bj)
+#pragma unroll
+                    for (int n = 0; n < 2; ++n) *(PG8_LAS f32x4*)(X + ((2 * ai + wr) * 2 + 1) * 256 + bj * HALF + col + 4 * n) = acc[ai][bj][3][n]; }
+        asm volatile("s_waitcnt lgkmcnt(0)" ::: "memory"); __builtin_amdgcn_s_barrier(); asm volatile("" ::: "memory");
+        const float e0 = (fr == 0) ? 1.f : 0.f, e15 = (fr == 15) ? 1.f : 0.f;
+#pragma unroll
+        for (int n = 0; n < 2; ++n) {
+            f32x4 w[2][4];
+#pragma unroll
+            for (int bj = 0; bj < 2; ++bj) {
+#pragma unroll
+                for (int k = 0; k < 3; ++k) w[bj][k] = *(const f32x4*)((const char*)(cw + (size_t)k * 2 * dff + bj * dff + 4 * n) + voff);
+                w[bj][3] = *(const f32x4*)((const char*)(cb + bj * dff + 4 * n) + voff); }
+#pragma unroll
+            for (int ai = 0; ai < 2; ++ai) { const int sg = 2 * ai + wr; const int slotP = (sg > 0) ? (sg - 1) * 2 + 1 : 8, slotN = (sg < 3) ? (sg + 1) * 2 : 8;
+                f32x4 saved[2], haloN[2];
+#pragma unroll
+                for (int bj = 0; bj < 2; ++bj) { saved[bj] = *(const PG8_LAS f32x4*)(X + slotP * 256 + bj * HALF + col + 4 * n); haloN[bj] = *(const PG8_LAS f32x4*)(X + slotN * 256 + bj * HALF + col + 4 * n); }
+#pragma unroll
+                for (int m = 0; m < 4; ++m) { const int r = rbase + ai * HALF + m * 16, g = gbase + r; const int S = (g < 65536) ? 2048 : 4096; const int t = g & (S - 1);
+                    const float hp = (t != 0) ? 1.f : 0.f, hn = (t != S - 1) ? 1.f : 0.f;
+                    f32x4 y[2];
+#pragma unroll
+                    for (int bj = 0; bj < 2; ++bj) { const f32x4 cur = acc[ai][bj][m][n]; const f32x4 nx = (m < 3) ? acc[ai][bj][m < 3 ? m + 1 : 3][n] : haloN[bj];
+#pragma unroll
+                        for (int i = 0; i < 4; ++i) {
+                            const float pin = PG8_DPPF(0.f, cur[i], 0x111, true) + e0 * PG8_DPPF(0.f, saved[bj][i], 0x121, true);
+                            const float nin = PG8_DPPF(0.f, cur[i], 0x101, true) + e15 * PG8_DPPF(0.f, nx[i], 0x12f, true);
+                            y[bj][i] = (w[bj][1][i] * cur[i] + w[bj][3][i]) + (w[bj][0][i] * (hp * pin) + w[bj][2][i] * (hn * nin)); }
+                        saved[bj] = cur; }
+                    float o[4];
+#pragma unroll
+                    for (int i = 0; i < 4; ++i) { const float a = y[0][i], gg = y[1][i];
+                        const float z = -2.302208198f * (gg + 0.044715f * gg * gg * gg);
+                        o[i] = a * gg * __builtin_amdgcn_rcpf(1.0f + __builtin_amdgcn_exp2f(z)); }
+                    u32x2 pk; pk.x = cvt_pk_bf16(o[0], o[1]); pk.y = cvt_pk_bf16(o[2], o[3]);
+                    if (r >= 1 && r <= 254 && g < Mrows) *(u32x2*)(ACT + (size_t)g * dff + cbase + 4 * n) = pk;
+                    __builtin_amdgcn_sched_barrier(0); } } }
     }
 };
 
@@ -182,6 +256,7 @@
     const size_t kstep = (size_t)(BK * 2);
     const size_t hstep = (size_t)HALF * K * 2;
     const size_t tstep = 2 * hstep;
+    const size_t tstepA = g.a_tstep ? g.a_tstep : tstep;
     const unsigned ldsw = (unsigned)wid * 1024u;
     const int aoff = lds_byte(wr * 64 + fr, fq * 8), boff = lds_byte(wc * 32 + fr, fq * 8);
 #define PG8_SA(b, h) (((b) * 2 + (h)) * HTB)
@@ -208,7 +283,7 @@
 #pragma unroll
                 for (int n = 0; n < 2; ++n) acc[a][b][m][n] = (f32x4){0.f, 0.f, 0.f, 0.f};
     bf16x8 At[4][2], B0[2][2], B1[2][2];
-    const char* cA = (const char*)g.A + (size_t)cur.pm * tstep; const char* cB = (const char*)g.Bt + (size_t)cur.pn * tstep;
+    const char* cA = (const char*)g.A + (size_t)cur.pm * tstepA; const char* cB = (const char*)g.Bt + (size_t)cur.pn * tstep;
     S.a_ready(cur);
     if constexpr (Epi::MIDSCALE) E.prep(lds, tid, cur, wr, fr);
     if constexpr (SP2) {
@@ -226,7 +301,7 @@
     }
     for (;;) {
         const bool has_next = S.next(ui + 1, nxt);
-        const char* nA = has_next ? (const char*)g.A + (size_t)nxt.pm * tstep : cA; const char* nB = has_next ? (const char*)g.Bt + (size_t)nxt.pn * tstep : cB;
+        const char* nA = has_next ? (const char*)g.A + (size_t)nxt.pm * tstepA : cA; const char* nB = has_next ? (const char*)g.Bt + (size_t)nxt.pn * tstep : cB;
         for (int t = 0; t < nt; t += 2) {
             if constexpr (Epi::MIDSCALE) { if (t == (nt >> 1)) E.midscale(acc, lds, tid); }
             const bool last = (t == nt - 2);
@@ -263,7 +338,7 @@
             }
         }
         if constexpr (ALIGN_EPI) { if (wr == 0) PG8_BAR; }
-        if constexpr (!Epi::AFTER_DRAIN) { E(acc, cur, wr, wc, fr, fq); S.done(cur); }
+        if constexpr (Epi::FULL) { E.full(acc, cur, wr, wc, fr, fq, lds, tid); S.done(cur); } else if constexpr (!Epi::AFTER_DRAIN) { E(acc, cur, wr, wc, fr, fq); S.done(cur); }
         if (!has_next) break;
 #pragma unroll
         for (int a = 0; a < 2; ++a)
@@ -649,7 +724,7 @@
     for (int o = 1; o < 64; o <<= 1) v += __shfl_xor(v, o);
     return v;
 }
-__device__ __forceinline__ void p0_transpose_item(const float* W, int K, int N, bf16* WT, LAS float* scr, int item, int lane, const float* gain, const float* gain_hi, int ksplit, int nlo, int nhi, float nscale) {
+__device__ __forceinline__ void p0_transpose_item(const float* W, int K, int N, bf16* WT, LAS float* scr, int item, int lane, const float* gain, const float* gain_hi, int ksplit, int nlo, int nhi, float nscale, bool upmap = false) {
     const int nblk = N / 32, kb = item / nblk, nb = item % nblk, k0 = 64 * kb, n0 = 32 * nb;
 #pragma unroll 8
     for (int i = 0; i < 32; ++i) { const int kk = 2 * i + (lane >> 5); float w = W[(size_t)(k0 + kk) * N + n0 + (lane & 31)]; if (gain) w *= (k0 < ksplit ? gain[k0 + kk] : gain_hi[k0 + kk - ksplit]); scr[kk * 33 + (lane & 31)] = w; }
@@ -658,7 +733,8 @@
 #pragma unroll
     for (int j = 0; j < 4; ++j) { const int n = (lane >> 3) + 8 * j; const LAS float* s = scr + (8 * c) * 33 + n; const float ns = (n0 + n >= nlo && n0 + n < nhi) ? nscale : 1.0f;
         v4u o; o.x = pk2(s[0 * 33] * ns, s[1 * 33] * ns); o.y = pk2(s[2 * 33] * ns, s[3 * 33] * ns); o.z = pk2(s[4 * 33] * ns, s[5 * 33] * ns); o.w = pk2(s[6 * 33] * ns, s[7 * 33] * ns);
-        *(v4u*)(WT + (size_t)(n0 + n) * K + k0 + 8 * c) = o; }
+        int nn = n0 + n; if (upmap) nn = (nn < DFF) ? 256 * (nn / 128) + (nn % 128) : 256 * ((nn - DFF) / 128) + 128 + ((nn - DFF) % 128);
+        *(v4u*)(WT + (size_t)nn * K + k0 + 8 * c) = o; }
     asm volatile("s_waitcnt lgkmcnt(0)" ::: "memory");
 }
 __device__ __forceinline__ void sincos_cw(float a, float& s, float& c) {
@@ -700,7 +776,7 @@
             int r = it;
             if (r < I_IN) { p0_transpose_item(KIN(5), DM, NPROJ, Win_t, scr, r, lane, nullptr, nullptr, 0, na_body::COL_QB, na_body::COL_KB, C2); continue; } r -= I_IN;
             if (r < I_OUT) { p0_transpose_item(KIN(11), DM, DM, Wout_t, scr, r, lane, KIN(9), KIN(10), 512, 0, 0, 1.f); continue; } r -= I_OUT;
-            if (r < I_UP) { p0_transpose_item(KIN(13), DM, NUP, Wup_t, scr, r, lane, KIN(12), nullptr, 1 << 30, 0, 0, 1.f); continue; } r -= I_UP;
+            if (r < I_UP) { p0_transpose_item(KIN(13), DM, NUP, Wup_t, scr, r, lane, KIN(12), nullptr, 1 << 30, 0, 0, 1.f, true); continue; } r -= I_UP;
             if (r < I_DOWN) { p0_transpose_item(KIN(16), DFF, DM, Wdown_t, scr, r, lane, nullptr, nullptr, 0, 0, 0, 1.f); continue; } r -= I_DOWN;
             if (r < I_GATE) { p0_transpose_item(KIN(18), DM, DM, Wgate_t, scr, r, lane, KIN(17), nullptr, 1 << 30, 0, 0, 1.f); continue; } r -= I_GATE;
             p0_transpose_item(KIN(19), PLE, DM, Wple_t, scr, r, lane, nullptr, nullptr, 0, 0, 0, 1.f);
@@ -796,57 +872,14 @@
     }
     grid.sync();
 
-    for (int ch = 0; ch < FFN_CHUNKS; ++ch) {
-        const int crow0 = ch * M_CHUNK;
-        {
-            PHASE_PTRS(); bf16* const Wup_t = (bf16*)(ws + WS_WUP); bf16* const H1B = (bf16*)(ws + WS_H1B); bf16* const U = (bf16*)(ws + WS_U);
-            pg8::Gemm g{H1B + (size_t)crow0 * DM, Wup_t, M_CHUNK, NUP, DM}; pg8::StaticOrder S; S.init(M_CHUNK, NUP, G, bx);
-            pg8::EpiBf16Rs E{U, NUP, ssq2 + crow0};
-            pg8::gemm_phase<pg8::EpiBf16Rs, pg8::StaticOrder, true, true>(L, g, S, E);
-        }
-        grid.sync();
-        {
-            PHASE_PTRS(); const bf16* const U = (const bf16*)(ws + WS_U); bf16* const ACT = (bf16*)(ws + WS_ACT);
-            const float* cw = KIN(14); const float* cb = KIN(15);
-            constexpr int RG = 16, NCH = DFF / 8, NITEM = (M_CHUNK / RG) * NCH;
-            for (int item = bx * (NWAVES * 64) + tid; item < NITEM; item += G * NWAVES * 64) {
-                const int rg = item / NCH, c8 = (item % NCH) * 8; const int lm0 = rg * RG, m0 = crow0 + lm0;
-                const int S_len = (m0 < M_PROMPT) ? S_PROMPT : S_SAMPLE; const int t0 = m0 & (S_len - 1);
-                float wa[3][8], wg[3][8], ba[8], bg[8];
-#pragma unroll
-                for (int k = 0; k < 3; ++k)
-#pragma unroll
-                    for (int q = 0; q < 2; ++q) { const f32x4 a4 = *(const f32x4*)(cw + (size_t)k * NUP + c8 + 4 * q), g4 = *(const f32x4*)(cw + (size_t)k * NUP + DFF + c8 + 4 * q);
-                        wa[k][4 * q] = a4.x; wa[k][4 * q + 1] = a4.y; wa[k][4 * q + 2] = a4.z; wa[k][4 * q + 3] = a4.w; wg[k][4 * q] = g4.x; wg[k][4 * q + 1] = g4.y; wg[k][4 * q + 2] = g4.z; wg[k][4 * q + 3] = g4.w; }
-#pragma unroll
-                for (int q = 0; q < 2; ++q) { const f32x4 a4 = *(const f32x4*)(cb + c8 + 4 * q), g4 = *(const f32x4*)(cb + DFF + c8 + 4 * q);
-                    ba[4 * q] = a4.x; ba[4 * q + 1] = a4.y; ba[4 * q + 2] = a4.z; ba[4 * q + 3] = a4.w; bg[4 * q] = g4.x; bg[4 * q + 1] = g4.y; bg[4 * q + 2] = g4.z; bg[4 * q + 3] = g4.w; }
-                const bf16* up = U + (size_t)lm0 * NUP + c8;
-                v4u pa = (v4u){0u, 0u, 0u, 0u}, pg = pa, ca, cgv, na, ng;
-                if (t0 != 0) { pa = *(const v4u*)(up - NUP); pg = *(const v4u*)(up - NUP + DFF); }
-                ca = *(const v4u*)up; cgv = *(const v4u*)(up + DFF);
-#pragma unroll 4
-                for (int rr = 0; rr < RG; ++rr) {
-                    const bool has_next = (rr < RG - 1) || (t0 + RG < S_len);
-                    if (has_next) { na = *(const v4u*)(up + (size_t)(rr + 1) * NUP); ng = *(const v4u*)(up + (size_t)(rr + 1) * NUP + DFF); } else { na = (v4u){0u, 0u, 0u, 0u}; ng = na; }
-                    v4u w;
-#pragma unroll
-                    for (int q = 0; q < 4; ++q) {
-                        const float a_lo = wa[0][2 * q] * bflo(pa[q]) + wa[1][2 * q] * bflo(ca[q]) + wa[2][2 * q] * bflo(na[q]) + ba[2 * q];
-                        const float a_hi = wa[0][2 * q + 1] * bfhi(pa[q]) + wa[1][2 * q + 1] * bfhi(ca[q]) + wa[2][2 * q + 1] * bfhi(na[q]) + ba[2 * q + 1];
-                        const float g_lo = wg[0][2 * q] * bflo(pg[q]) + wg[1][2 * q] * bflo(cgv[q]) + wg[2][2 * q] * bflo(ng[q]) + bg[2 * q];
-                        const float g_hi = wg[0][2 * q + 1] * bfhi(pg[q]) + wg[1][2 * q + 1] * bfhi(cgv[q]) + wg[2][2 * q + 1] * bfhi(ng[q]) + bg[2 * q + 1];
-                        const float z_lo = -2.302208198f * (g_lo + 0.044715f * g_lo * g_lo * g_lo), z_hi = -2.302208198f * (g_hi + 0.044715f * g_hi * g_hi * g_hi);
-                        const float ge_lo = g_lo * __builtin_amdgcn_rcpf(1.0f + __builtin_amdgcn_exp2f(z_lo)), ge_hi = g_hi * __builtin_amdgcn_rcpf(1.0f + __builtin_amdgcn_exp2f(z_hi));
-                        w[q] = pk2(a_lo * ge_lo, a_hi * ge_hi);
-                    }
-                    *(v4u*)(ACT + (size_t)(m0 + rr) * DFF + c8) = w;
-                    pa = ca; pg = cgv; ca = na; cgv = ng;
-                }
-            }
-        }
-        grid.sync();
-    }
+    {
+        PHASE_PTRS(); bf16* const Wup_t = (bf16*)(ws + WS_WUP); bf16* const H1B = (bf16*)(ws + WS_H1B); bf16* const ACT = (bf16*)(ws + WS_ACT);
+        constexpr int NM_UP = (M_ALL + 253) / 254;
+        pg8::Gemm g{H1B - DM, Wup_t, NM_UP * 256, NUP, DM, (size_t)254 * DM * 2}; pg8::StaticOrder S; S.init(NM_UP * 256, NUP, G, bx);
+        pg8::EpiConvGate E{ACT, ssq2, KIN(14), KIN(15), M_ALL, DFF};
+        pg8::gemm_phase<pg8::EpiConvGate, pg8::StaticOrder, true, true>(L, g, S, E);
+    }
+    grid.sync();
 
     {
         PHASE_PTRS(); bf16* const ACT = (bf16*)(ws + WS_ACT); bf16* const Wdown_t = (bf16*)(ws + WS_WDOWN); bf16* const H2B = (bf16*)(ws + WS_H2B); bf16* const H1B = (bf16*)(ws + WS_H1B);
```

Result: faster. 3.659 ms (-6.9%).
